# Optimization experiments

Hardware: AMD Instinct MI355X
Metric: run time of the kernel (lower is better)

The kernel has to match this reference:

```python
"""Hybrid autoregressive decoder trunk (DEPTH layers).

Each layer (pre-RMSNorm before every sub-layer, plain residual adds):
  1. h += 1/2 * SwiGLU_1(norm(h))                        (macaron first half-step)
  2. h += W_out [ S5-SSM group | Diff-attention group ]   (parallel head groups reading one
     normalised input through ONE combined input projection; outputs concatenated)
  3. h += CrossAttn(norm(h), norm(mem))                   (4 heads into 256 memory tokens)
  4. h += 1/2 * SwiGLU_2(norm(h))                        (macaron second half-step)
final RMSNorm.

Inputs: x (BATCH, SEQ, D_MODEL), mem (BATCH, MEM_LEN, D_MODEL), per-layer parameters stacked
along a leading DEPTH axis, one T5 relative-bias table (NUM_BUCKETS, DIFF_HEADS) shared by all layers.
Output: (BATCH, SEQ, D_MODEL).
"""
import math
import jax, jax.numpy as jnp
from jax import lax


D_MODEL = 1024
BATCH = 4
SEQ = 8192
DEPTH = 2

MEM_LEN = 256
SSM_WIDTH = D_MODEL // 2
SSM_GROUP = 16
SSM_GROUPS = SSM_WIDTH // SSM_GROUP
SSM_STATE = 64
DIFF_WIDTH = D_MODEL - SSM_WIDTH
DIFF_HEADS = 4
DIFF_V_DIM = DIFF_WIDTH // DIFF_HEADS
DIFF_QK_DIM = DIFF_V_DIM // 2
MIX_WIDTH = SSM_WIDTH + DIFF_WIDTH
IN_PROJ_WIDTH = SSM_WIDTH + 3 * DIFF_WIDTH
XATTN_HEADS = 4
XATTN_HEAD_DIM = D_MODEL // XATTN_HEADS
D_FF = ((8 * D_MODEL // 3 + 127) // 128) * 128
NUM_BUCKETS = 32
MAX_DISTANCE = 128
Q_BLOCK = 128
EPS = 1e-6


def rms_norm(x, gain):
    x32 = x.astype(jnp.float32)
    y = x32 * lax.rsqrt(jnp.mean(x32 * x32, axis=-1, keepdims=True) + EPS)
    return (y * gain.astype(jnp.float32)).astype(x.dtype)


def swiglu(x, w_gate, w_up, w_down):
    return (jax.nn.silu(x @ w_gate) * (x @ w_up)) @ w_down


def rel_bucket(rel):
    """T5 unidirectional bucket of distance rel = q_pos - k_pos (negative -> bucket 0, masked later)."""
    n = jnp.maximum(rel, 0)
    max_exact = NUM_BUCKETS // 2
    n_f = jnp.maximum(n, 1).astype(jnp.float32)
    large = max_exact + (jnp.log(n_f / max_exact) / math.log(MAX_DISTANCE / max_exact)
                         * (NUM_BUCKETS - max_exact)).astype(jnp.int32)
    large = jnp.minimum(large, NUM_BUCKETS - 1)
    return jnp.where(n < max_exact, n, large)


def s5_scan(u, lam_re, lam_im, b_re, b_im, c_re, c_im, d, log_dt):
    """u: (B, L, G, H) real. Complex diagonal state (G, P) per group, ZOH discretisation.
    Returns Re(C state) + D * u, shape (B, L, G, H), float32."""
    f32 = jnp.float32
    u32 = u.astype(f32)
    lam = lax.complex(jnp.minimum(lam_re.astype(f32), -1e-4), lam_im.astype(f32))
    dt = jnp.exp(log_dt.astype(f32))[:, None]
    lam_bar = jnp.exp(lam * dt)
    b = lax.complex(b_re.astype(f32), b_im.astype(f32))
    b_bar = ((lam_bar - 1.0) / lam)[:, :, None] * b
    bu = jnp.einsum('gph,blgh->blgp', b_bar, u32.astype(jnp.complex64))
    a = jnp.broadcast_to(lam_bar, (1, u.shape[1]) + lam_bar.shape)

    def combine(e_i, e_j):
        a_i, b_i = e_i
        a_j, b_j = e_j
        return a_j * a_i, a_j * b_i + b_j

    _, states = lax.associative_scan(combine, (a, bu), axis=1)
    c = lax.complex(c_re.astype(f32), c_im.astype(f32))
    return jnp.real(jnp.einsum('ghp,blgp->blgh', c, states)) + d.astype(f32) * u32


def diff_attention(q, k, v, lam, rel_bias):
    """Causal differential attention swept over 128-query blocks.
    q, k: (B, L, H, 2, dqk); v: (B, L, H, dv); lam scalar; rel_bias (NUM_BUCKETS, H)."""
    f32 = jnp.float32
    B, L = q.shape[0], q.shape[1]
    nb = L // Q_BLOCK
    scale = DIFF_QK_DIM ** -0.5
    k32 = k.astype(f32)
    v32 = v.astype(f32)
    q_blocks = q.astype(f32).reshape(B, nb, Q_BLOCK, DIFF_HEADS, 2, DIFF_QK_DIM).transpose(1, 0, 2, 3, 4, 5)
    starts = jnp.arange(nb, dtype=jnp.int32) * Q_BLOCK
    k_pos = jnp.arange(L, dtype=jnp.int32)
    table = rel_bias.astype(f32)

    def block(args):
        qb, start = args
        rel = (start + jnp.arange(Q_BLOCK, dtype=jnp.int32))[:, None] - k_pos[None, :]
        bias = table[rel_bucket(rel)].transpose(2, 0, 1)
        s = jnp.einsum('bqhmd,bkhmd->bhmqk', qb, k32) * scale + bias[None, :, None]
        s = jnp.where(rel >= 0, s, -jnp.inf)
        p = jax.nn.softmax(s, axis=-1)
        a = p[:, :, 0] - lam * p[:, :, 1]
        return jnp.einsum('bhqk,bkhe->bqhe', a, v32)

    out = lax.map(block, (q_blocks, starts))
    return out.transpose(1, 0, 2, 3, 4).reshape(B, L, DIFF_HEADS, DIFF_V_DIM)


def hybrid_mixer(u, w_in, lam_re, lam_im, b_re, b_im, c_re, c_im, d, log_dt, w_glu, b_glu,
                 ssm_out_norm, lq1, lk1, lq2, lk2, subln, w_out, rel_bias, lam_init):
    f32 = jnp.float32
    B, L, _ = u.shape
    z = u @ w_in
    o0 = SSM_WIDTH
    ssm_in = z[..., :o0].reshape(B, L, SSM_GROUPS, SSM_GROUP)
    q = z[..., o0:o0 + DIFF_WIDTH].reshape(B, L, DIFF_HEADS, 2, DIFF_QK_DIM)
    k = z[..., o0 + DIFF_WIDTH:o0 + 2 * DIFF_WIDTH].reshape(B, L, DIFF_HEADS, 2, DIFF_QK_DIM)
    v = z[..., o0 + 2 * DIFF_WIDTH:].reshape(B, L, DIFF_HEADS, DIFF_V_DIM)

    y = s5_scan(ssm_in, lam_re, lam_im, b_re, b_im, c_re, c_im, d, log_dt).reshape(B, L, SSM_WIDTH)
    y = jax.nn.gelu(y).astype(u.dtype) @ w_glu + b_glu
    y_val, y_gate = jnp.split(y, 2, axis=-1)
    y_ssm = rms_norm(y_val * jax.nn.sigmoid(y_gate), ssm_out_norm)

    lam = (jnp.exp(jnp.sum(lq1.astype(f32) * lk1.astype(f32)))
           - jnp.exp(jnp.sum(lq2.astype(f32) * lk2.astype(f32))) + lam_init)
    o = diff_attention(q, k, v, lam, rel_bias)
    o = rms_norm(o, subln) * (1.0 - lam_init)
    y_attn = o.reshape(B, L, DIFF_WIDTH).astype(u.dtype)

    return jnp.concatenate([y_ssm.astype(u.dtype), y_attn], axis=-1) @ w_out


def memory_cross_attention(hq, m, wq, wkv, wo):
    f32 = jnp.float32
    B, L, _ = hq.shape
    q = (hq @ wq).reshape(B, L, XATTN_HEADS, XATTN_HEAD_DIM)
    kv = (m @ wkv).reshape(B, m.shape[1], 2, XATTN_HEADS, XATTN_HEAD_DIM)
    s = jnp.einsum('bqhd,bkhd->bhqk', q.astype(f32), kv[:, :, 0].astype(f32)) * XATTN_HEAD_DIM ** -0.5
    p = jax.nn.softmax(s, axis=-1)
    o = jnp.einsum('bhqk,bkhd->bqhd', p, kv[:, :, 1].astype(f32)).astype(hq.dtype)
    return o.reshape(B, L, D_MODEL) @ wo


def setup_inputs(seed: int = 0) -> dict:
    key = jax.random.key(seed)
    ks = jax.random.split(key, 40)
    f32 = jnp.float32

    def nrm(k, shape, scale):
        return jax.random.normal(k, shape, f32) * scale

    def gain(k, shape):
        return 1.0 + 0.01 * jax.random.normal(k, shape, f32)

    Lr, D, F, G, P, H = DEPTH, D_MODEL, D_FF, SSM_GROUPS, SSM_STATE, SSM_GROUP
    lam_im0 = jnp.broadcast_to(math.pi * jnp.arange(P, dtype=f32), (Lr, G, P))
    return {
        "x": nrm(ks[0], (BATCH, SEQ, D), 1.0),
        "mem": nrm(ks[1], (BATCH, MEM_LEN, D), 1.0),
        "rel_bias": nrm(ks[2], (NUM_BUCKETS, DIFF_HEADS), 0.5),
        "ffn1_norm": gain(ks[3], (Lr, D)),
        "ffn1_w_gate": nrm(ks[4], (Lr, D, F), D ** -0.5),
        "ffn1_w_up": nrm(ks[5], (Lr, D, F), D ** -0.5),
        "ffn1_w_down": nrm(ks[6], (Lr, F, D), F ** -0.5),
        "mix_norm": gain(ks[7], (Lr, D)),
        "w_in": nrm(ks[8], (Lr, D, IN_PROJ_WIDTH), D ** -0.5),
        "ssm_lambda_re": -0.5 + 0.01 * jax.random.normal(ks[9], (Lr, G, P), f32),
        "ssm_lambda_im": lam_im0 + 0.01 * jax.random.normal(ks[10], (Lr, G, P), f32),
        "ssm_b_re": nrm(ks[11], (Lr, G, P, H), (2.0 * H) ** -0.5),
        "ssm_b_im": nrm(ks[12], (Lr, G, P, H), (2.0 * H) ** -0.5),
        "ssm_c_re": nrm(ks[13], (Lr, G, H, P), (2.0 * P) ** -0.5),
        "ssm_c_im": nrm(ks[14], (Lr, G, H, P), (2.0 * P) ** -0.5),
        "ssm_d": nrm(ks[15], (Lr, G, H), 1.0),
        "ssm_log_dt": jax.random.uniform(ks[16], (Lr, G), f32, math.log(1e-3), math.log(1e-1)),
        "ssm_w_glu": nrm(ks[17], (Lr, SSM_WIDTH, 2 * SSM_WIDTH), SSM_WIDTH ** -0.5),
        "ssm_b_glu": nrm(ks[18], (Lr, 2 * SSM_WIDTH), 0.01),
        "ssm_out_norm": gain(ks[19], (Lr, SSM_WIDTH)),
        "diff_lambda_q1": nrm(ks[20], (Lr, DIFF_QK_DIM), 0.1),
        "diff_lambda_k1": nrm(ks[21], (Lr, DIFF_QK_DIM), 0.1),
        "diff_lambda_q2": nrm(ks[22], (Lr, DIFF_QK_DIM), 0.1),
        "diff_lambda_k2": nrm(ks[23], (Lr, DIFF_QK_DIM), 0.1),
        "diff_subln": gain(ks[24], (Lr, DIFF_V_DIM)),
        "w_out": nrm(ks[25], (Lr, MIX_WIDTH, D), MIX_WIDTH ** -0.5),
        "xattn_norm": gain(ks[26], (Lr, D)),
        "mem_norm": gain(ks[27], (Lr, D)),
        "xattn_wq": nrm(ks[28], (Lr, D, D), D ** -0.5),
        "xattn_wkv": nrm(ks[29], (Lr, D, 2 * D), D ** -0.5),
        "xattn_wo": nrm(ks[30], (Lr, D, D), D ** -0.5),
        "ffn2_norm": gain(ks[31], (Lr, D)),
        "ffn2_w_gate": nrm(ks[32], (Lr, D, F), D ** -0.5),
        "ffn2_w_up": nrm(ks[33], (Lr, D, F), D ** -0.5),
        "ffn2_w_down": nrm(ks[34], (Lr, F, D), F ** -0.5),
        "final_norm": gain(ks[35], (D,)),
    }


def reference(x, mem, rel_bias, ffn1_norm, ffn1_w_gate, ffn1_w_up, ffn1_w_down, mix_norm, w_in,
              ssm_lambda_re, ssm_lambda_im, ssm_b_re, ssm_b_im, ssm_c_re, ssm_c_im, ssm_d,
              ssm_log_dt, ssm_w_glu, ssm_b_glu, ssm_out_norm, diff_lambda_q1, diff_lambda_k1,
              diff_lambda_q2, diff_lambda_k2, diff_subln, w_out, xattn_norm, mem_norm, xattn_wq,
              xattn_wkv, xattn_wo, ffn2_norm, ffn2_w_gate, ffn2_w_up, ffn2_w_down, final_norm):
    h = x
    for l in range(DEPTH):
        lam_init = 0.8 - 0.6 * math.exp(-0.3 * l)
        h = h + 0.5 * swiglu(rms_norm(h, ffn1_norm[l]), ffn1_w_gate[l], ffn1_w_up[l], ffn1_w_down[l])
        h = h + hybrid_mixer(rms_norm(h, mix_norm[l]), w_in[l], ssm_lambda_re[l], ssm_lambda_im[l],
                             ssm_b_re[l], ssm_b_im[l], ssm_c_re[l], ssm_c_im[l], ssm_d[l],
                             ssm_log_dt[l], ssm_w_glu[l], ssm_b_glu[l], ssm_out_norm[l],
                             diff_lambda_q1[l], diff_lambda_k1[l], diff_lambda_q2[l],
                             diff_lambda_k2[l], diff_subln[l], w_out[l], rel_bias, lam_init)
        h = h + memory_cross_attention(rms_norm(h, xattn_norm[l]), rms_norm(mem, mem_norm[l]),
                                       xattn_wq[l], xattn_wkv[l], xattn_wo[l])
        h = h + 0.5 * swiglu(rms_norm(h, ffn2_norm[l]), ffn2_w_gate[l], ffn2_w_up[l], ffn2_w_down[l])
    return rms_norm(h, final_norm)
```

## Files before the change

kernel.hip:

```cpp
#include <hip/hip_runtime.h>
#include <hip/hip_cooperative_groups.h>
#include <cstdio>
#include <cstdint>
namespace cg = cooperative_groups;

#define LAS __attribute__((address_space(3)))
typedef unsigned short bf16_t;
typedef short bf16x8 __attribute__((ext_vector_type(8)));
typedef float f32x4 __attribute__((ext_vector_type(4)));
typedef float f32x2 __attribute__((ext_vector_type(2)));
typedef unsigned u32x4 __attribute__((ext_vector_type(4)));
typedef unsigned u32x2 __attribute__((ext_vector_type(2)));
typedef __bf16 bf16x2_t __attribute__((ext_vector_type(2)));

#ifndef PROBE
#define PROBE 0
#endif
#ifndef ATT_VAR
#define ATT_VAR 0
#endif
#ifndef DEBUG_CHECK
#define DEBUG_CHECK 0
#endif

constexpr int D = 1024, BATCH = 4, SEQ = 8192, T = BATCH * SEQ, DEPTH = 2, MEM = 256, FF = 2816;
constexpr int SSMW = 512, NG = 32, NP = 64, CH = 32  , NCH = SEQ / CH  , UPW = 640  ;
constexpr float EPS = 1e-6f, LOG2E = 1.4426950408889634f;

constexpr size_t MiB = 1u << 20;
constexpr size_t WS_CTL = 0;
constexpr size_t WS_SS = 466 * MiB;
constexpr size_t WS_SSM_SS = WS_SS + 9 * (size_t)T * 64;
constexpr size_t WS_SMALL = 3 * MiB;
constexpr size_t WS_MEMN = 4 * MiB;
constexpr size_t WS_KX = 8 * MiB;
constexpr size_t WS_VXT = 12 * MiB;
constexpr size_t WS_W = 16 * MiB, W_LAYER = 76 * MiB;
constexpr size_t W_GU1 = 0, W_D1 = 11 * MiB, W_GU2 = 16 * MiB + MiB / 2, W_D2 = 27 * MiB + MiB / 2, W_IN = 33 * MiB, W_GLU = 37 * MiB, W_OUT = 38 * MiB,
                 W_Q = 40 * MiB, W_KV = 42 * MiB, W_O = 46 * MiB, W_BM = 48 * MiB, W_MT = 56 * MiB;
constexpr size_t WS_HB = WS_W + 2 * W_LAYER;
constexpr size_t WS_AR = WS_HB + 64 * MiB;
constexpr size_t AR_UP = 0, AR_Q = 40 * MiB, AR_K = 72 * MiB, AR_VT = 104 * MiB, AR_Y = 136 * MiB, AR_MIX = 168 * MiB;
constexpr size_t AR_QX = 0, AR_P = 64 * MiB, AR_OX = 128 * MiB, AR_HID = 0;
constexpr size_t WS_END = WS_SSM_SS + 2 * (size_t)T * 64;

constexpr int LDS_BYTES = 155648;
constexpr int LDS_RED = 131072; constexpr int LDS_XB = 131072 + 8192;
constexpr int LDS_RS = 131072 + 8192 + 256, RS_MAX_UNITS = 12;

struct Args { const float* in[36]; float* out; unsigned char* ws; };
typedef const __attribute__((address_space(4))) Args* KArgsP;
#define KARGS() ({ KArgsP _p = (KArgsP)__builtin_amdgcn_kernarg_segment_ptr(); asm volatile("" : "+s"(_p)); _p; })

__device__ __forceinline__ unsigned cvtpk(float lo, float hi) { f32x2 v = {lo, hi}; bf16x2_t b = __builtin_convertvector(v, bf16x2_t); return __builtin_bit_cast(unsigned, b); }
__device__ __forceinline__ float bf2f(bf16_t x) { return __uint_as_float((unsigned)x << 16); }
__device__ __forceinline__ float wave_sum(float v) {
#pragma unroll
    for (int o = 1; o < 64; o <<= 1) v += __shfl_xor(v, o);
    return v;
}
__device__ __forceinline__ float fq_sum(float v) { v += __shfl_xor(v, 16); v += __shfl_xor(v, 32); return v; }
__device__ __forceinline__ float max3f(float a, float b, float c) { float r; asm("v_max3_f32 %0, %1, %2, %3" : "=v"(r) : "v"(a), "v"(b), "v"(c)); return r; }
__device__ __forceinline__ float max2f(float a, float b) { float r; asm("v_max_f32_e32 %0, %1, %2" : "=v"(r) : "v"(a), "v"(b)); return r; }
__device__ __forceinline__ float xl_max(float v) {
    u32x2 r = __builtin_amdgcn_permlane32_swap(__float_as_uint(v), __float_as_uint(v), false, false); v = max2f(__uint_as_float(r[0]), __uint_as_float(r[1]));
    r = __builtin_amdgcn_permlane16_swap(__float_as_uint(v), __float_as_uint(v), false, false); return max2f(__uint_as_float(r[0]), __uint_as_float(r[1]));
}
__device__ __forceinline__ float fq_max(float v) { v = fmaxf(v, __shfl_xor(v, 16)); v = fmaxf(v, __shfl_xor(v, 32)); return v; }
__device__ __forceinline__ u32x4 pack8(f32x4 a, f32x4 b) { u32x4 w; w.x = cvtpk(a[0], a[1]); w.y = cvtpk(a[2], a[3]); w.z = cvtpk(b[0], b[1]); w.w = cvtpk(b[2], b[3]); return w; }
__device__ __forceinline__ float fast_exp2(float x) { return __builtin_amdgcn_exp2f(x); }
__device__ __forceinline__ float fast_rcp(float x) { return __builtin_amdgcn_rcpf(x); }
__device__ __forceinline__ float sigmoidf_(float x) { return fast_rcp(1.f + fast_exp2(-x * LOG2E)); }


__device__ __forceinline__ float ss_sum16(const float* ss16, int row) {
    const f32x4* p = (const f32x4*)(ss16 + (size_t)row * 16); const f32x4 a = p[0], b = p[1], c = p[2], d = p[3];
    return (((a[0] + a[1]) + (a[2] + a[3])) + ((b[0] + b[1]) + (b[2] + b[3]))) + (((c[0] + c[1]) + (c[2] + c[3])) + ((d[0] + d[1]) + (d[2] + d[3])));
}
#define XB_TMO      128
#define XB_XCNT(j)  (256  + 64 * (j))
#define XB_XSUB(j)  (1280 + 64 * (j))
#define XB_XGEN(j)  (2304 + 64 * (j))
#define XB_TOP      3328
#define XB_TOPGEN   3392
#define XCD_BAR_WORDS 3456
#define XB_SPIN_CAP (1u << 22)
__device__ __forceinline__ unsigned xb_ld(unsigned* p)              { return __hip_atomic_load(p, __ATOMIC_RELAXED, __HIP_MEMORY_SCOPE_AGENT); }
__device__ __forceinline__ unsigned xb_add(unsigned* p, unsigned v) { return __hip_atomic_fetch_add(p, v, __ATOMIC_RELAXED, __HIP_MEMORY_SCOPE_AGENT); }
__device__ __forceinline__ unsigned xb_xcc_id() { return (unsigned)__builtin_amdgcn_s_getreg((3 << 11) | 20) & 0xFu; }
#define XB_SPIN(cond, bar) do { unsigned _sp = 0; while (cond) { __builtin_amdgcn_s_sleep(1); \
    if ((++_sp & 255u) == 0u) { if (xb_ld(&(bar)[XB_TMO])) break; if (_sp > XB_SPIN_CAP) { atomicAdd(&(bar)[XB_TMO], 1u); break; } } } } while (0)
struct XcdBarrier { unsigned* bar; unsigned x; volatile LAS unsigned* st; };
__device__ __forceinline__ XcdBarrier xcd_barrier_post(unsigned* bar, volatile LAS unsigned* st) {
    XcdBarrier b; b.bar = bar; b.x = xb_xcc_id(); b.st = st;
    if (threadIdx.x == 0) (void)xb_add(&bar[XB_XCNT(b.x)], 1u);
    return b;
}
__device__ __forceinline__ void xcd_barrier_complete(unsigned* bar, unsigned x, unsigned& nloc, unsigned& nx) {
    const unsigned G = gridDim.x * gridDim.y * gridDim.z;
    unsigned sum, cnt, mine, sp = 0u;
    for (;;) {
        sum = 0u; cnt = 0u; mine = 0u;
#pragma unroll
        for (unsigned j = 0; j < 16; ++j) { const unsigned c = xb_ld(&bar[XB_XCNT(j)]); sum += c; cnt += (c > 0u) ? 1u : 0u; mine = (j == x) ? c : mine; }
        if (sum == G) break;
        __builtin_amdgcn_s_sleep(1);
        if ((++sp & 255u) == 0u) { if (xb_ld(&bar[XB_TMO])) break; if (sp > XB_SPIN_CAP) { atomicAdd(&bar[XB_TMO], 1u); break; } }
    }
    nloc = mine > 0u ? mine : 1u; nx = cnt > 0u ? cnt : 1u;
}
__device__ __forceinline__ void xcd_barrier(const XcdBarrier& b) {
    asm volatile("s_waitcnt vmcnt(0)" ::: "memory");
    __syncthreads();
    if (threadIdx.x == 0) {
        unsigned* bar = b.bar;
        __builtin_amdgcn_s_waitcnt(0);
        unsigned nloc = b.st[0], nx = b.st[1];
        if (nloc == 0u) { xcd_barrier_complete(bar, b.x, nloc, nx); b.st[0] = nloc; b.st[1] = nx; }
        const unsigned old = xb_add(&bar[XB_XSUB(b.x)], 1u);
        const unsigned gen = old / nloc;
        if (old + 1u == (gen + 1u) * nloc) {
            __builtin_amdgcn_fence(__ATOMIC_RELEASE, "agent");
            asm volatile("s_waitcnt vmcnt(0)" ::: "memory");
            const unsigned og = xb_add(&bar[XB_TOP], 1u);
            const unsigned tg = og / nx;
            if (og + 1u == (tg + 1u) * nx) xb_add(&bar[XB_TOPGEN], 1u);
            else XB_SPIN(xb_ld(&bar[XB_TOPGEN]) == tg, bar);
            __builtin_amdgcn_fence(__ATOMIC_ACQUIRE, "agent");
            xb_add(&bar[XB_XGEN(b.x)], 1u);
            asm volatile("s_waitcnt vmcnt(0)" ::: "memory");
        } else {
            XB_SPIN(xb_ld(&bar[XB_XGEN(b.x)]) == gen, bar);
            __builtin_amdgcn_fence(__ATOMIC_ACQUIRE, "agent");
            asm volatile("s_waitcnt vmcnt(0)" ::: "memory");
        }
    }
    __syncthreads();
}

constexpr int BM = 256, BK = 64, HALF = 128, HTB = HALF * BK * 2, NXCD = 8, WGM = 8;
__host__ __device__ __forceinline__ int lds_byte(int r, int c) { const int st = (r >> 4) * 2 + (c >> 5), rr = r & 15, cc = c & 31, ob = rr * 64 + cc * 2; return st * 1024 + (ob ^ (((ob >> 9) & 1) << 5)); }
__host__ __device__ __forceinline__ void stage_rc(int b, int& R, int& C) { const int st = b / 1024, sb = b % 1024, swz = sb ^ (((sb >> 9) & 1) << 5); R = (st >> 1) * 16 + swz / 64; C = (st & 1) * 32 + (swz % 64) / 2; }
__host__ __device__ __forceinline__ int perm32(int rho) { const int n = rho >> 4, i = rho & 15; return 8 * (i >> 2) + 4 * n + (i & 3); }

struct Unit { int pm, pn, bz, ui; unsigned a_off, b_off; };

struct StdSched {
    int nM, nN, nwg, G, c, lda, ldb;
    __device__ void init(int M, int N, int G_, int c_, int lda_, int ldb_) { nM = M / BM; nN = N / BM; nwg = nM * nN; G = G_; c = c_; lda = lda_; ldb = ldb_; }
    __device__ bool next(int i, Unit& u) const {
        const long L = (long)i * G + c; if (L >= nwg) return false;
        int wgid = (int)L; { const int q = nwg / NXCD, r = nwg % NXCD, xcd = wgid % NXCD, off = wgid / NXCD; wgid = (xcd < r ? xcd * (q + 1) : r * (q + 1) + (xcd - r) * q) + off; }
        const int nig = WGM * nN, gid = wgid / nig, fm = gid * WGM, gsz = (nM - fm) < WGM ? (nM - fm) : WGM;
        u.pm = fm + ((wgid % nig) % gsz); u.pn = (wgid % nig) / gsz; u.bz = 0;
        u.a_off = (unsigned)(u.pm * BM) * (unsigned)lda; u.b_off = (unsigned)(u.pn * BM) * (unsigned)ldb; return true;
    }
};
struct Ssm1Sched {
    int c;
    __device__ bool next(int i, Unit& u) const {
        if (i > 0 || c >= BATCH * NG) return false;
        u.pm = 0; u.pn = 0; u.bz = c; u.a_off = (unsigned)c * NCH * UPW; u.b_off = (unsigned)(c & 31) * 256 * 512; return true;
    }
};
struct WkvSched {
    int G, c;
    __device__ bool next(int i, Unit& u) const {
        if (c < 128) return false;
        const int L = (c - 128) + i * (G - 128); if (L >= 64) return false;
        const int layer = L >> 5, rem = L & 31; u.pm = rem >> 3; u.pn = rem & 7; u.bz = layer;
        u.a_off = (unsigned)layer * 1024 * 1024 + (unsigned)u.pm * 256 * 1024; u.b_off = (unsigned)layer * (unsigned)(W_LAYER / 2) + (unsigned)u.pn * 256 * 1024; return true;
    }
};
struct Ssm2Sched {
    int G, c;
    __device__ bool next(int i, Unit& u) const {
        const int L = c + i * G; if (L >= 2 * BATCH * NG) return false;
        u.bz = L >> 1; u.pn = L & 1; u.pm = 0; u.a_off = (unsigned)u.bz * NCH * UPW; u.b_off = ((unsigned)(u.bz & 31) * 512 + (unsigned)u.pn * 256) * UPW; return true;
    }
};
struct XaSched {
    int G, c; unsigned bs_b, bs_h;
    __device__ bool next(int i, Unit& u) const {
        const int L = c + i * G; if (L >= 512) return false;
        const int bh = L >> 5; u.pm = L & 31; u.pn = 0; u.bz = bh; const int b = bh >> 2, h = bh & 3;
        u.a_off = ((unsigned)(b * SEQ + u.pm * 256)) * 1024 + h * 256; u.b_off = (unsigned)b * bs_b + (unsigned)h * bs_h; return true;
    }
};

template <class Epi, class Sched, bool ALIGN_EPI>
__device__ __forceinline__ void gemm_phase(LAS unsigned char* lds, const bf16_t* Ab, const bf16_t* Bb, int lda, int ldb, int K, const Sched& S, Epi& E) {
    int tid = threadIdx.x; asm volatile("" : "+v"(tid));
    const int wid = __builtin_amdgcn_readfirstlane(tid >> 6), lane = tid & 63, wr = wid >> 2, wc = wid & 3, fr = lane & 15, fq = lane >> 4;
    const int nt = K / BK;
    unsigned voffA[2], voffB[2]; int aoff, boff;
#define PG8_LANEOFFS(tt) do { _Pragma("unroll") for (int i = 0; i < 2; ++i) { int R, C; stage_rc((tt) * 16 + i * 8192, R, C); const int Rb = (R & ~31) + perm32(R & 31); \
        voffA[i] = (unsigned)(R * lda + C) * 2u; voffB[i] = (unsigned)(Rb * ldb + C) * 2u; } \
        aoff = lds_byte(wr * 64 + ((tt) & 15), (((tt) >> 4) & 3) * 8); boff = lds_byte(wc * 32 + ((tt) & 15), (((tt) >> 4) & 3) * 8); } while (0)
    PG8_LANEOFFS(tid);
    const unsigned kstep = (unsigned)(BK * 2);
    const unsigned hstepA = (unsigned)HALF * lda * 2, hstepB = (unsigned)HALF * ldb * 2;
    const unsigned ldsw = (unsigned)wid * 1024u;
#define PG8_SA(b, h) (((b) * 2 + (h)) * HTB)
#define PG8_SB(b, h) ((4 + (b) * 2 + (h)) * HTB)
#define PG8_STAGE(bufoff, gbase, voff) do { _Pragma("unroll") for (int _i = 0; _i < 2; ++_i) \
        __builtin_amdgcn_global_load_lds((const unsigned*)((const char*)(gbase) + (voff)[_i]), (LAS unsigned*)(lds + (bufoff) + ldsw + _i * 8192), 16, 0, 0); } while (0)
#define PG8_LDA(dst, b, h) do { _Pragma("unroll") for (int m = 0; m < 4; ++m) _Pragma("unroll") for (int k = 0; k < 2; ++k) dst[m][k] = *(const LAS bf16x8*)(lds + PG8_SA(b, h) + aoff + m * 2048 + k * 1024); } while (0)
#define PG8_LDB(dst, b, h) do { _Pragma("unroll") for (int n = 0; n < 2; ++n) _Pragma("unroll") for (int k = 0; k < 2; ++k) dst[n][k] = *(const LAS bf16x8*)(lds + PG8_SB(b, h) + boff + n * 2048 + k * 1024); } while (0)
#define PG8_MMA(ai, bj, At, Bt) do { __builtin_amdgcn_s_setprio(1); _Pragma("unroll") for (int m = 0; m < 4; ++m) _Pragma("unroll") for (int n = 0; n < 2; ++n) _Pragma("unroll") for (int k = 0; k < 2; ++k) \
        acc[ai][bj][m][n] = __builtin_amdgcn_mfma_f32_16x16x32_bf16(Bt[n][k], At[m][k], acc[ai][bj][m][n], 0, 0, 0); __builtin_amdgcn_s_setprio(0); } while (0)
#define PG8_WAIT_V(n) asm volatile("s_waitcnt vmcnt(" #n ")" ::: "memory")
#define PG8_WAIT_L(n) asm volatile("s_waitcnt lgkmcnt(" #n ")" ::: "memory")
#define PG8_BAR __builtin_amdgcn_s_barrier()
#define PG8_SCHED __builtin_amdgcn_sched_barrier(0)
    Unit cur, nxt; int ui = 0;
    if (!S.next(0, cur)) return;
    cur.ui = 0;
    if constexpr (Epi::HAS_RS) {
        LAS float* rst = (LAS float*)(lds + LDS_RS);
        for (int i = (tid >> 8); i < RS_MAX_UNITS; i += 2) { Unit uu; if (!S.next(i, uu)) break; const int row = uu.pm * 256 + (tid & 255); rst[i * 256 + (tid & 255)] = rsqrtf(ss_sum16(E.ss, row) * (1.f / D) + EPS); }
        __syncthreads();
    }
    f32x4 acc[2][2][4][2];
#pragma unroll
    for (int a = 0; a < 2; ++a)
#pragma unroll
        for (int b = 0; b < 2; ++b)
#pragma unroll
            for (int m = 0; m < 4; ++m)
#pragma unroll
                for (int n = 0; n < 2; ++n) acc[a][b][m][n] = (f32x4){0.f, 0.f, 0.f, 0.f};
    bf16x8 At[4][2], B0[2][2], B1[2][2];
    const char* cA = (const char*)(Ab + cur.a_off); const char* cB = (const char*)(Bb + cur.b_off);
    PG8_STAGE(PG8_SB(0, 0), cB, voffB); PG8_STAGE(PG8_SB(0, 1), cB + hstepB, voffB); PG8_STAGE(PG8_SA(0, 0), cA, voffA); PG8_STAGE(PG8_SA(0, 1), cA + hstepA, voffA);
    if (wr == 1) PG8_BAR;
    PG8_WAIT_V(2); PG8_BAR;
    PG8_STAGE(PG8_SB(1, 0), cB + kstep, voffB); PG8_STAGE(PG8_SA(1, 0), cA + kstep, voffA); PG8_STAGE(PG8_SB(1, 1), cB + hstepB + kstep, voffB);
    PG8_WAIT_V(6); PG8_BAR;
    for (;;) {
        const bool has_next = S.next(ui + 1, nxt); nxt.ui = ui + 1;
        const char* nA = has_next ? (const char*)(Ab + nxt.a_off) : cA; const char* nB = has_next ? (const char*)(Bb + nxt.b_off) : cB;
        for (int t = 0; t < nt; t += 2) {
            const bool last = (t == nt - 2);
            const char* a1 = cA + (unsigned)(t + 1) * kstep;
            const char* a2 = last ? nA : cA + (unsigned)(t + 2) * kstep; const char* b2 = last ? nB : cB + (unsigned)(t + 2) * kstep;
            const char* a3 = a2 + kstep; const char* b3 = b2 + kstep;
            PG8_LDB(B0, 0, 0); PG8_LDB(B1, 0, 1); PG8_SCHED; PG8_LDA(At, 0, 0); PG8_STAGE(PG8_SA(1, 1), a1 + hstepA, voffA);
            PG8_WAIT_V(8); PG8_WAIT_L(0); PG8_BAR; PG8_MMA(0, 0, At, B0); PG8_MMA(0, 1, At, B1); PG8_BAR; PG8_SCHED;
            PG8_LDA(At, 0, 1); PG8_STAGE(PG8_SB(0, 0), b2, voffB); PG8_STAGE(PG8_SB(0, 1), b2 + hstepB, voffB); PG8_STAGE(PG8_SA(0, 0), a2, voffA);
            PG8_WAIT_V(8); PG8_WAIT_L(0); PG8_BAR; PG8_MMA(1, 0, At, B0); PG8_MMA(1, 1, At, B1); PG8_BAR; PG8_SCHED;
            PG8_LDB(B0, 1, 0); PG8_LDB(B1, 1, 1); PG8_SCHED; PG8_LDA(At, 1, 0); PG8_STAGE(PG8_SA(0, 1), a2 + hstepA, voffA);
            PG8_WAIT_V(8); PG8_WAIT_L(0); PG8_BAR; PG8_MMA(0, 0, At, B0); PG8_MMA(0, 1, At, B1); PG8_BAR; PG8_SCHED;
            PG8_LDA(At, 1, 1); PG8_STAGE(PG8_SB(1, 0), b3, voffB); PG8_STAGE(PG8_SB(1, 1), b3 + hstepB, voffB); PG8_STAGE(PG8_SA(1, 0), a3, voffA);
            PG8_WAIT_V(8); PG8_WAIT_L(0); PG8_BAR; PG8_MMA(1, 0, At, B0); PG8_MMA(1, 1, At, B1); PG8_BAR; PG8_SCHED;
        }
        if constexpr (ALIGN_EPI) { if (wr == 0) PG8_BAR; }
        if constexpr (!Epi::AFTER_DRAIN) { int t2 = threadIdx.x; asm volatile("" : "+v"(t2)); E(acc, cur, wr, wc, t2 & 15, (t2 >> 4) & 3); }
        if (!has_next) break;
#pragma unroll
        for (int a = 0; a < 2; ++a)
#pragma unroll
            for (int b = 0; b < 2; ++b)
#pragma unroll
                for (int m = 0; m < 4; ++m)
#pragma unroll
                    for (int n = 0; n < 2; ++n) acc[a][b][m][n] = (f32x4){0.f, 0.f, 0.f, 0.f};
        cur = nxt; cA = nA; cB = nB; ++ui;
        { int t3 = threadIdx.x; asm volatile("" : "+v"(t3)); PG8_LANEOFFS(t3); }
        if constexpr (ALIGN_EPI) { if (wr == 1) PG8_BAR; }
    }
    PG8_WAIT_V(0);
    if constexpr (!ALIGN_EPI) { if (wr == 0) PG8_BAR; }
    PG8_BAR;
    if constexpr (Epi::AFTER_DRAIN) { E.fused(acc, cur, wr, wc, fr, fq, lds, wid, lane); }
#undef PG8_LANEOFFS
#undef PG8_SA
#undef PG8_SB
#undef PG8_STAGE
#undef PG8_LDA
#undef PG8_LDB
#undef PG8_MMA
#undef PG8_WAIT_V
#undef PG8_WAIT_L
#undef PG8_BAR
#undef PG8_SCHED
}

typedef f32x4 (&AccRef)[2][2][4][2];

struct EpiFfnUp {
    static constexpr bool AFTER_DRAIN = false, HAS_RS = true;
    bf16_t* H; const float* ss; const LAS float* rst;
    __device__ __forceinline__ void operator()(AccRef acc, const Unit& u, int wr, int wc, int fr, int fq) const {
#pragma unroll
        for (int ai = 0; ai < 2; ++ai)
#pragma unroll
            for (int m = 0; m < 4; ++m) {
                const int row = u.pm * 256 + ai * 128 + wr * 64 + m * 16 + fr;
                const float rs = rst[u.ui * 256 + ai * 128 + wr * 64 + m * 16 + fr];
                f32x4 o[2];
#pragma unroll
                for (int n = 0; n < 2; ++n)
#pragma unroll
                    for (int j = 0; j < 4; ++j) { const float g = acc[ai][0][m][n][j] * rs, up = acc[ai][1][m][n][j] * rs; o[n][j] = g * sigmoidf_(g) * up; }
                *(u32x4*)(H + (size_t)row * FF + u.pn * 128 + wc * 32 + 8 * fq) = pack8(o[0], o[1]);
            }
    }
};
struct EpiResid {
    static constexpr bool AFTER_DRAIN = false, HAS_RS = false;
    bf16_t* hb; float* ssn; float scale;
    __device__ __forceinline__ void operator()(AccRef acc, const Unit& u, int wr, int wc, int fr, int fq) const {
#pragma unroll
        for (int ai = 0; ai < 2; ++ai) {
            u32x4 ow[4][2];
#pragma unroll
            for (int m = 0; m < 4; ++m)
#pragma unroll
                for (int bj = 0; bj < 2; ++bj)
                    ow[m][bj] = *(const u32x4*)(hb + (size_t)(u.pm * 256 + ai * 128 + wr * 64 + m * 16 + fr) * D + u.pn * 256 + bj * 128 + wc * 32 + 8 * fq);
            __builtin_amdgcn_sched_barrier(0);
#pragma unroll
            for (int m = 0; m < 4; ++m) {
                const int row = u.pm * 256 + ai * 128 + wr * 64 + m * 16 + fr; float part = 0.f;
#pragma unroll
                for (int bj = 0; bj < 2; ++bj) {
                    const size_t idx = (size_t)row * D + u.pn * 256 + bj * 128 + wc * 32 + 8 * fq;
                    const u32x4 o4 = ow[m][bj];
                    f32x4 v0, v1;
                    v0[0] = __uint_as_float(o4.x << 16); v0[1] = __uint_as_float(o4.x & 0xffff0000u); v0[2] = __uint_as_float(o4.y << 16); v0[3] = __uint_as_float(o4.y & 0xffff0000u);
                    v1[0] = __uint_as_float(o4.z << 16); v1[1] = __uint_as_float(o4.z & 0xffff0000u); v1[2] = __uint_as_float(o4.w << 16); v1[3] = __uint_as_float(o4.w & 0xffff0000u);
                    v0 = v0 + acc[ai][bj][m][0] * scale; v1 = v1 + acc[ai][bj][m][1] * scale;
                    *(u32x4*)(hb + idx) = pack8(v0, v1);
                    part += (v0[0] * v0[0] + v0[1] * v0[1]) + (v0[2] * v0[2] + v0[3] * v0[3]) + (v1[0] * v1[0] + v1[1] * v1[1]) + (v1[2] * v1[2] + v1[3] * v1[3]);
                }
                part = fq_sum(part);
                if (fq == 0) ssn[(size_t)row * 16 + u.pn * 4 + wc] = part;
            }
            __builtin_amdgcn_sched_barrier(0);
        }
    }
};
struct EpiWin {
    static constexpr bool AFTER_DRAIN = false, HAS_RS = true;
    unsigned char* arp; const float* ss; const LAS float* rst;
    __device__ __forceinline__ void operator()(AccRef acc, const Unit& u, int wr, int wc, int fr, int fq) const {
        bf16_t* up = (bf16_t*)(arp + AR_UP); bf16_t* qb = (bf16_t*)(arp + AR_Q); bf16_t* kb = (bf16_t*)(arp + AR_K); bf16_t* vt = (bf16_t*)(arp + AR_VT);
        const int sel = u.pn >> 1;
#pragma unroll
        for (int ai = 0; ai < 2; ++ai)
#pragma unroll
            for (int m = 0; m < 4; ++m) {
                const int row = u.pm * 256 + ai * 128 + wr * 64 + m * 16 + fr;
                float rs = rst[u.ui * 256 + ai * 128 + wr * 64 + m * 16 + fr];
                if (sel == 1) rs *= 0.125f * LOG2E;
                const int b = row >> 13, t = row & (SEQ - 1);
#pragma unroll
                for (int bj = 0; bj < 2; ++bj) {
                    const int c = (u.pn & 1) * 256 + bj * 128 + wc * 32 + 8 * fq;
                    const f32x4 v0 = acc[ai][bj][m][0] * rs, v1 = acc[ai][bj][m][1] * rs;
                    if (sel == 0) { const int g = c >> 4, hi0 = c & 15;
                        *(u32x4*)(up + ((size_t)((b * NG + g) * NCH + (t >> 5))) * UPW + (t & 31) * 16 + hi0) = pack8(v0, v1);
                    } else if (sel == 1) { *(u32x4*)(qb + (size_t)row * 512 + c) = pack8(v0, v1);
                    } else if (sel == 2) { *(u32x4*)(kb + (size_t)row * 512 + c) = pack8(v0, v1);
                    } else { const int h = c >> 7, dv = c & 127; bf16_t* p = vt + ((size_t)((b * 4 + h) * 128 + dv)) * SEQ + t;
                        const u32x4 w = pack8(v0, v1);
                        p[0] = (bf16_t)(w.x & 0xffff); p[SEQ] = (bf16_t)(w.x >> 16); p[2 * SEQ] = (bf16_t)(w.y & 0xffff); p[3 * SEQ] = (bf16_t)(w.y >> 16);
                        p[4 * SEQ] = (bf16_t)(w.z & 0xffff); p[5 * SEQ] = (bf16_t)(w.z >> 16); p[6 * SEQ] = (bf16_t)(w.w & 0xffff); p[7 * SEQ] = (bf16_t)(w.w >> 16);
                    }
                }
            }
    }
};
__device__ __forceinline__ float gelu_tanh(float x) { const float z = 0.7978845608028654f * (x + 0.044715f * x * x * x); return x * fast_rcp(1.f + fast_exp2(-2.f * LOG2E * z)); }
struct EpiSsm2 {
    static constexpr bool AFTER_DRAIN = false, HAS_RS = false;
    bf16_t* yb;
    __device__ __forceinline__ void operator()(AccRef acc, const Unit& u, int wr, int wc, int fr, int fq) const {
        const int b = u.bz >> 5, g = u.bz & 31;
#pragma unroll
        for (int ai = 0; ai < 2; ++ai)
#pragma unroll
            for (int m = 0; m < 4; ++m) {
                const int ch = ai * 128 + wr * 64 + m * 16 + fr;
#pragma unroll
                for (int bj = 0; bj < 2; ++bj) {
                    const int cc = u.pn * 256 + bj * 128 + wc * 32 + 8 * fq, t = cc >> 4, ho0 = cc & 15;
                    f32x4 v0, v1;
#pragma unroll
                    for (int j = 0; j < 4; ++j) { v0[j] = gelu_tanh(acc[ai][bj][m][0][j]); v1[j] = gelu_tanh(acc[ai][bj][m][1][j]); }
                    *(u32x4*)(yb + ((size_t)(b * SEQ + ch * CH + t)) * 512 + g * 16 + ho0) = pack8(v0, v1);
                }
            }
    }
};
struct EpiGlu {
    static constexpr bool AFTER_DRAIN = false, HAS_RS = false;
    bf16_t* mix; const float* bglu; float* ssq;
    __device__ __forceinline__ void operator()(AccRef acc, const Unit& u, int wr, int wc, int fr, int fq) const {
        const int c0 = u.pn * 128 + wc * 32 + 8 * fq;
        const f32x4 bv0 = *(const f32x4*)(bglu + c0), bv1 = *(const f32x4*)(bglu + c0 + 4), bg0 = *(const f32x4*)(bglu + 512 + c0), bg1 = *(const f32x4*)(bglu + 512 + c0 + 4);
#pragma unroll
        for (int ai = 0; ai < 2; ++ai)
#pragma unroll
            for (int m = 0; m < 4; ++m) {
                const int row = u.pm * 256 + ai * 128 + wr * 64 + m * 16 + fr;
                f32x4 o0, o1; float part = 0.f;
#pragma unroll
                for (int j = 0; j < 4; ++j) {
                    o0[j] = (acc[ai][0][m][0][j] + bv0[j]) * sigmoidf_(acc[ai][1][m][0][j] + bg0[j]);
                    o1[j] = (acc[ai][0][m][1][j] + bv1[j]) * sigmoidf_(acc[ai][1][m][1][j] + bg1[j]);
                    part += o0[j] * o0[j] + o1[j] * o1[j];
                }
                *(u32x4*)(mix + (size_t)row * D + c0) = pack8(o0, o1);
                part = fq_sum(part);
                if (fq == 0) ssq[(size_t)row * 16 + u.pn * 4 + wc] = part;
            }
    }
};
struct EpiWq {
    static constexpr bool AFTER_DRAIN = false, HAS_RS = true;
    bf16_t* O; const float* ss; float mul; const LAS float* rst;
    __device__ __forceinline__ void operator()(AccRef acc, const Unit& u, int wr, int wc, int fr, int fq) const {
#pragma unroll
        for (int ai = 0; ai < 2; ++ai)
#pragma unroll
            for (int m = 0; m < 4; ++m) {
                const int row = u.pm * 256 + ai * 128 + wr * 64 + m * 16 + fr;
                const float rs = rst[u.ui * 256 + ai * 128 + wr * 64 + m * 16 + fr] * mul;
#pragma unroll
                for (int bj = 0; bj < 2; ++bj)
                    *(u32x4*)(O + (size_t)row * D + u.pn * 256 + bj * 128 + wc * 32 + 8 * fq) = pack8(acc[ai][bj][m][0] * rs, acc[ai][bj][m][1] * rs);
            }
    }
};
struct EpiWkv {
    static constexpr bool AFTER_DRAIN = false, HAS_RS = false;
    bf16_t *kx, *vxt;
    __device__ __forceinline__ void operator()(AccRef acc, const Unit& u, int wr, int wc, int fr, int fq) const {
        const size_t lo = (size_t)u.bz * 1024 * 1024;
#pragma unroll
        for (int ai = 0; ai < 2; ++ai)
#pragma unroll
            for (int m = 0; m < 4; ++m) {
                const int row = u.pm * 256 + ai * 128 + wr * 64 + m * 16 + fr;
#pragma unroll
                for (int bj = 0; bj < 2; ++bj) {
                    const int col = u.pn * 256 + bj * 128 + wc * 32 + 8 * fq;
                    const u32x4 w = pack8(acc[ai][bj][m][0], acc[ai][bj][m][1]);
                    if (u.pn < 4) *(u32x4*)(kx + lo + (size_t)row * 1024 + col) = w;
                    else { const int c2 = col - 1024, h = c2 >> 8, d = c2 & 255, b = row >> 8, mm = row & 255;
                        bf16_t* p = vxt + lo + ((size_t)((b * 4 + h) * 256 + d)) * 256 + mm;
                        p[0] = (bf16_t)(w.x & 0xffff); p[256] = (bf16_t)(w.x >> 16); p[512] = (bf16_t)(w.y & 0xffff); p[768] = (bf16_t)(w.y >> 16);
                        p[1024] = (bf16_t)(w.z & 0xffff); p[1280] = (bf16_t)(w.z >> 16); p[1536] = (bf16_t)(w.w & 0xffff); p[1792] = (bf16_t)(w.w >> 16); }
                }
            }
    }
};
struct EpiSoftmax {
    static constexpr bool AFTER_DRAIN = false, HAS_RS = false;
    bf16_t* P; LAS float* red;
    __device__ __forceinline__ void operator()(AccRef acc, const Unit& u, int wr, int wc, int fr, int fq) const {
        const int b = u.bz >> 2, h = u.bz & 3;
        float mx[2][4];
#pragma unroll
        for (int ai = 0; ai < 2; ++ai)
#pragma unroll
            for (int m = 0; m < 4; ++m) {
                float v = -INFINITY;
#pragma unroll
                for (int bj = 0; bj < 2; ++bj)
#pragma unroll
                    for (int n = 0; n < 2; ++n)
#pragma unroll
                        for (int j = 0; j < 4; ++j) v = fmaxf(v, acc[ai][bj][m][n][j]);
                v = fq_max(v);
                const int rl = ai * 128 + wr * 64 + m * 16 + fr;
                if (fq == 0) red[rl * 4 + wc] = v;
            }
        asm volatile("s_waitcnt lgkmcnt(0)" ::: "memory"); __builtin_amdgcn_s_barrier(); asm volatile("" ::: "memory");
#pragma unroll
        for (int ai = 0; ai < 2; ++ai)
#pragma unroll
            for (int m = 0; m < 4; ++m) {
                const int rl = ai * 128 + wr * 64 + m * 16 + fr;
                const f32x4 r4 = *(const LAS f32x4*)(red + rl * 4);
                const float M = fmaxf(fmaxf(r4[0], r4[1]), fmaxf(r4[2], r4[3]));
                float s = 0.f;
#pragma unroll
                for (int bj = 0; bj < 2; ++bj)
#pragma unroll
                    for (int n = 0; n < 2; ++n)
#pragma unroll
                        for (int j = 0; j < 4; ++j) { const float p = fast_exp2(acc[ai][bj][m][n][j] - M); acc[ai][bj][m][n][j] = p; s += p; }
                s = fq_sum(s);
                if (fq == 0) red[1024 + rl * 4 + wc] = s;
            }
        asm volatile("s_waitcnt lgkmcnt(0)" ::: "memory"); __builtin_amdgcn_s_barrier(); asm volatile("" ::: "memory");
#pragma unroll
        for (int ai = 0; ai < 2; ++ai)
#pragma unroll
            for (int m = 0; m < 4; ++m) {
                const int rl = ai * 128 + wr * 64 + m * 16 + fr;
                const f32x4 r4 = *(const LAS f32x4*)(red + 1024 + rl * 4);
                const float inv = 1.f / ((r4[0] + r4[1]) + (r4[2] + r4[3]));
                const size_t row = (size_t)b * SEQ + u.pm * 256 + rl;
#pragma unroll
                for (int bj = 0; bj < 2; ++bj)
                    *(u32x4*)(P + row * D + h * 256 + bj * 128 + wc * 32 + 8 * fq) = pack8(acc[ai][bj][m][0] * inv, acc[ai][bj][m][1] * inv);
            }
    }
};
struct EpiNull {
    static constexpr bool AFTER_DRAIN = false, HAS_RS = false;
    float* sink;
    __device__ __forceinline__ void operator()(AccRef acc, const Unit& u, int wr, int wc, int fr, int fq) const {
        float t = 0.f;
#pragma unroll
        for (int ai = 0; ai < 2; ++ai)
#pragma unroll
            for (int bj = 0; bj < 2; ++bj)
#pragma unroll
                for (int m = 0; m < 4; ++m)
#pragma unroll
                    for (int n = 0; n < 2; ++n) t += acc[ai][bj][m][n][0] + acc[ai][bj][m][n][1] + acc[ai][bj][m][n][2] + acc[ai][bj][m][n][3];
        if (t == 12345.678f) sink[u.pm] = t;
    }
};
struct EpiPV {
    static constexpr bool AFTER_DRAIN = false, HAS_RS = false;
    bf16_t* O;
    __device__ __forceinline__ void operator()(AccRef acc, const Unit& u, int wr, int wc, int fr, int fq) const {
        const int b = u.bz >> 2, h = u.bz & 3;
#pragma unroll
        for (int ai = 0; ai < 2; ++ai)
#pragma unroll
            for (int m = 0; m < 4; ++m) {
                const size_t row = (size_t)b * SEQ + u.pm * 256 + ai * 128 + wr * 64 + m * 16 + fr;
#pragma unroll
                for (int bj = 0; bj < 2; ++bj)
                    *(u32x4*)(O + row * D + h * 256 + bj * 128 + wc * 32 + 8 * fq) = pack8(acc[ai][bj][m][0], acc[ai][bj][m][1]);
            }
    }
};
struct EpiSsm1 {
    static constexpr bool AFTER_DRAIN = true, HAS_RS = false;
    bf16_t* up; const float *lam_re, *lam_im, *log_dt;
    __device__ __forceinline__ void operator()(AccRef, const Unit&, int, int, int, int) const {}
    __device__ __forceinline__ void fused(AccRef acc, const Unit& u, int wr, int wc, int fr, int fq, LAS unsigned char* lds, int wid, int lane) const {
        LAS float* L = (LAS float*)lds;
#pragma unroll
        for (int ai = 0; ai < 2; ++ai)
#pragma unroll
            for (int m = 0; m < 4; ++m) {
                const int rl = ai * 128 + wr * 64 + m * 16 + fr;
#pragma unroll
                for (int n = 0; n < 2; ++n) { const int col = wc * 32 + 8 * fq + 4 * n; *(LAS f32x4*)(L + rl * 128 + (col ^ ((rl & 15) << 3))) = acc[ai][0][m][n]; }
            }
        __syncthreads();
        if (wid == 0) {
            const int g = u.bz & 31, p = lane;
            const float dt = expf(log_dt[g]) * (float)CH;
            const float lr = fminf(lam_re[g * NP + p], -1e-4f), li = lam_im[g * NP + p];
            const float mag = expf(lr * dt); float sn, cs; sincosf(li * dt, &sn, &cs);
            const float ar = mag * cs, aim = mag * sn;
            float xr = 0.f, xi = 0.f;
            unsigned* dst = (unsigned*)(up + (size_t)u.bz * NCH * UPW + 512) + p;
            for (int c = 0; c < NCH; ++c) {
                dst[(size_t)c * (UPW / 2)] = cvtpk(xr, xi);
                const f32x2 l2 = *(const LAS f32x2*)(L + c * 128 + ((2 * p) ^ ((c & 15) << 3)));
                const float nr = ar * xr - aim * xi + l2[0], ni = ar * xi + aim * xr + l2[1];
                xr = nr; xi = ni;
            }
        }
        __syncthreads();
    }
};

struct GainSpec { const float* g1; const float* g2; float g2s; };
__device__ __forceinline__ float gain_of(const GainSpec& gs, int k) {
    if (!gs.g1) return 1.f;
    if (gs.g2 && k >= 512) return gs.g2[(k - 512) & 127] * gs.g2s;
    return gs.g1[k];
}
__device__ __forceinline__ void transpose_item(const float* W, int K, int N, bf16_t* WT, bool il, int nh, int hb, const GainSpec gs, LAS float* scr, int item, int lane) {
    const int nblk = N / 32, kb = item / nblk, nb = item % nblk, k0 = 64 * kb, n0 = 32 * nb;
    float tv[32];
#pragma unroll
    for (int i = 0; i < 32; ++i) { const int kk = 2 * i + (lane >> 5); tv[i] = W[(size_t)(k0 + kk) * N + n0 + (lane & 31)]; }
#pragma unroll
    for (int i = 0; i < 32; ++i) { const int kk = 2 * i + (lane >> 5); scr[kk * 33 + (lane & 31)] = tv[i] * gain_of(gs, k0 + kk); }
    asm volatile("s_waitcnt lgkmcnt(0)" ::: "memory");
    const int c = lane & 7;
#pragma unroll
    for (int j = 0; j < 4; ++j) { const int n = (lane >> 3) + 8 * j; const LAS float* s = scr + (8 * c) * 33 + n;
        u32x4 o; o.x = cvtpk(s[0 * 33], s[1 * 33]); o.y = cvtpk(s[2 * 33], s[3 * 33]); o.z = cvtpk(s[4 * 33], s[5 * 33]); o.w = cvtpk(s[6 * 33], s[7 * 33]);
        int row = n0 + n; if (il) { const int jj = row % nh, half = hb + row / nh; row = (jj >> 7) * 256 + half * 128 + (jj & 127); }
        *(u32x4*)(WT + (size_t)row * K + k0 + 8 * c) = o; }
    asm volatile("s_waitcnt lgkmcnt(0)" ::: "memory");
}

__device__ __forceinline__ void ssm_matrices(KArgsP a, int l, int g, LAS unsigned char* lds, bf16_t* Bm, bf16_t* Mt) {
    int tid = threadIdx.x; asm volatile("" : "+v"(tid));
    LAS f32x2* lamtab = (LAS f32x2*)lds;
    LAS f32x2* cc = (LAS f32x2*)(lds + 16896);
    LAS f32x2* bb = (LAS f32x2*)(lds + 16896 + 8192);
    LAS float* Kt = (LAS float*)(lds + 16896 + 16384);
    const float* lam_re = a->in[9] + (size_t)(l * NG + g) * NP; const float* lam_im = a->in[10] + (size_t)(l * NG + g) * NP;
    const float* b_re = a->in[11] + (size_t)(l * NG + g) * NP * 16; const float* b_im = a->in[12] + (size_t)(l * NG + g) * NP * 16;
    const float* c_re = a->in[13] + (size_t)(l * NG + g) * 16 * NP; const float* c_im = a->in[14] + (size_t)(l * NG + g) * 16 * NP;
    const float* dd = a->in[15] + (size_t)(l * NG + g) * 16;
    const float dt = expf(a->in[16][l * NG + g]);
    for (int idx = tid; idx < 33 * 64; idx += 512) { const int tau = idx >> 6, p = idx & 63;
        const float lr = fminf(lam_re[p], -1e-4f), li = lam_im[p]; const float zr = lr * dt * (float)tau, zi = li * dt * (float)tau;
        const float mag = expf(zr); float sn, cs; sincosf(zi, &sn, &cs); lamtab[idx] = (f32x2){mag * cs, mag * sn}; }
    for (int idx = tid; idx < 1024; idx += 512) {
        cc[idx] = (f32x2){c_re[idx], c_im[idx]};
        const int p = idx >> 4;
        const float lr = fminf(lam_re[p], -1e-4f), li = lam_im[p]; const float mag = expf(lr * dt); float sn, cs; sincosf(li * dt, &sn, &cs);
        const float ar = mag * cs - 1.f, ai = mag * sn, den = 1.f / (lr * lr + li * li);
        const float qr = (ar * lr + ai * li) * den, qi = (ai * lr - ar * li) * den;
        const float br = b_re[idx], bi = b_im[idx];
        bb[idx] = (f32x2){qr * br - qi * bi, qr * bi + qi * br};
    }
    __syncthreads();
    for (int idx = tid; idx < 32 * 256; idx += 512) { const int tau = idx >> 8, ho = (idx >> 4) & 15, hi = idx & 15; float s = 0.f;
        for (int p = 0; p < NP; ++p) { const f32x2 c = cc[ho * 64 + p], lm = lamtab[tau * 64 + p], b = bb[p * 16 + hi];
            const float wr_ = c[0] * lm[0] - c[1] * lm[1], wi_ = c[0] * lm[1] + c[1] * lm[0]; s += wr_ * b[0] - wi_ * b[1]; }
        if (tau == 0 && ho == hi) s += dd[ho];
        Kt[idx] = s; }
    __syncthreads();
    for (int ch = tid; ch < 512 * 80; ch += 512) { const int n = ch / 80, kc = ch % 80, t = n >> 4, ho = n & 15, k0 = kc * 8; float v[8];
        if (k0 < 512) { const int s = k0 >> 4, hi0 = k0 & 15;
#pragma unroll
            for (int j = 0; j < 8; ++j) v[j] = (s <= t) ? Kt[(t - s) * 256 + ho * 16 + hi0 + j] : 0.f;
        } else { const int p0 = (k0 - 512) >> 1;
#pragma unroll
            for (int j = 0; j < 4; ++j) { const f32x2 c = cc[ho * 64 + p0 + j], lm = lamtab[(t + 1) * 64 + p0 + j];
                v[2 * j] = c[0] * lm[0] - c[1] * lm[1]; v[2 * j + 1] = -(c[0] * lm[1] + c[1] * lm[0]); } }
        u32x4 o; o.x = cvtpk(v[0], v[1]); o.y = cvtpk(v[2], v[3]); o.z = cvtpk(v[4], v[5]); o.w = cvtpk(v[6], v[7]);
        *(u32x4*)(Mt + (size_t)n * UPW + k0) = o; }
    for (int ch = tid; ch < 256 * 64; ch += 512) { const int n = ch >> 6, k0 = (ch & 63) * 8; float v[8];
        if (n < 128) { const int p = n >> 1, ri = n & 1, s = k0 >> 4, hi0 = k0 & 15; const f32x2 lm = lamtab[(CH - 1 - s) * 64 + p];
#pragma unroll
            for (int j = 0; j < 8; ++j) { const f32x2 b = bb[p * 16 + hi0 + j]; v[j] = ri ? (lm[0] * b[1] + lm[1] * b[0]) : (lm[0] * b[0] - lm[1] * b[1]); }
        } else {
#pragma unroll
            for (int j = 0; j < 8; ++j) v[j] = 0.f; }
        u32x4 o; o.x = cvtpk(v[0], v[1]); o.y = cvtpk(v[2], v[3]); o.z = cvtpk(v[4], v[5]); o.w = cvtpk(v[6], v[7]);
        *(u32x4*)(Bm + (size_t)n * 512 + k0) = o; }
    __syncthreads();
}

__device__ __forceinline__ void prologue(KArgsP a, LAS unsigned char* lds, int G) {
    unsigned char* ws = a->ws;
    int tid = threadIdx.x; asm volatile("" : "+v"(tid));
    const int lane = tid & 63, wave = tid >> 6, bid = blockIdx.x;
    for (int it = bid; it < DEPTH * NG; it += G) { const int l = it >> 5, g = it & 31;
        ssm_matrices(a, l, g, lds, (bf16_t*)(ws + WS_W + l * W_LAYER + W_BM) + (size_t)g * 256 * 512, (bf16_t*)(ws + WS_W + l * W_LAYER + W_MT) + (size_t)g * 512 * UPW); }
    if (bid == 0) {
        float* sm = (float*)(ws + WS_SMALL);
        if (tid < 128) { const int l = tid >> 6, i = tid & 63;
            const float d1 = wave_sum(a->in[20][l * 64 + i] * a->in[21][l * 64 + i]), d2 = wave_sum(a->in[22][l * 64 + i] * a->in[23][l * 64 + i]);
            if (i == 0) sm[l] = expf(d1) - expf(d2) + (0.8f - 0.6f * expf(-0.3f * (float)l)); }
        for (int idx = tid; idx < 4 * 132; idx += 512) { const int h = idx / 132, n = idx % 132; int bk;
            if (n < 16) bk = n; else { const float nf = (float)n; int lg = 16 + (int)(logf(nf / 16.f) / 2.0794415416798357f * 16.f); bk = lg < 31 ? lg : 31; }
            sm[16 + idx] = a->in[2][bk * 4 + h] * LOG2E; }
    }
    { LAS float* scr = (LAS float*)(lds + wave * 16384);
      const int gw = bid * 8 + wave, NGW = G * 8;
      const int nssm = (G > DEPTH * NG) ? DEPTH * NG : 0;
      for (int it = (bid - nssm) * 8 + wave; bid >= nssm && it < DEPTH * 12288; it += (G - nssm) * 8) {
          const int l = it / 12288; int r = it % 12288; unsigned char* wl = ws + WS_W + l * W_LAYER;
          const GainSpec none{nullptr, nullptr, 0.f};
          if (r < 1408) { transpose_item(a->in[4] + (size_t)l * D * FF, D, FF, (bf16_t*)(wl + W_GU1), true, FF, 0, GainSpec{a->in[3] + l * D, nullptr, 0.f}, scr, r, lane); continue; } r -= 1408;
          if (r < 1408) { transpose_item(a->in[5] + (size_t)l * D * FF, D, FF, (bf16_t*)(wl + W_GU1), true, FF, 1, GainSpec{a->in[3] + l * D, nullptr, 0.f}, scr, r, lane); continue; } r -= 1408;
          if (r < 1408) { transpose_item(a->in[6] + (size_t)l * FF * D, FF, D, (bf16_t*)(wl + W_D1), false, 1, 0, none, scr, r, lane); continue; } r -= 1408;
          if (r < 1408) { transpose_item(a->in[32] + (size_t)l * D * FF, D, FF, (bf16_t*)(wl + W_GU2), true, FF, 0, GainSpec{a->in[31] + l * D, nullptr, 0.f}, scr, r, lane); continue; } r -= 1408;
          if (r < 1408) { transpose_item(a->in[33] + (size_t)l * D * FF, D, FF, (bf16_t*)(wl + W_GU2), true, FF, 1, GainSpec{a->in[31] + l * D, nullptr, 0.f}, scr, r, lane); continue; } r -= 1408;
          if (r < 1408) { transpose_item(a->in[34] + (size_t)l * FF * D, FF, D, (bf16_t*)(wl + W_D2), false, 1, 0, none, scr, r, lane); continue; } r -= 1408;
          if (r < 1024) { transpose_item(a->in[8] + (size_t)l * D * 2048, D, 2048, (bf16_t*)(wl + W_IN), false, 1, 0, GainSpec{a->in[7] + l * D, nullptr, 0.f}, scr, r, lane); continue; } r -= 1024;
          if (r < 256) { transpose_item(a->in[17] + (size_t)l * 512 * 1024, 512, 1024, (bf16_t*)(wl + W_GLU), true, 512, 0, none, scr, r, lane); continue; } r -= 256;
          if (r < 512) { transpose_item(a->in[25] + (size_t)l * D * D, D, D, (bf16_t*)(wl + W_OUT), false, 1, 0, GainSpec{a->in[19] + l * 512, a->in[24] + l * 128, 1.f - (0.8f - 0.6f * expf(-0.3f * (float)l))}, scr, r, lane); continue; } r -= 512;
          if (r < 512) { transpose_item(a->in[28] + (size_t)l * D * D, D, D, (bf16_t*)(wl + W_Q), false, 1, 0, GainSpec{a->in[26] + l * D, nullptr, 0.f}, scr, r, lane); continue; } r -= 512;
          if (r < 1024) { transpose_item(a->in[29] + (size_t)l * D * 2048, D, 2048, (bf16_t*)(wl + W_KV), false, 1, 0, none, scr, r, lane); continue; } r -= 1024;
          transpose_item(a->in[30] + (size_t)l * D * D, D, D, (bf16_t*)(wl + W_O), false, 1, 0, none, scr, r, lane);
      }
      for (int row = gw; row < T + DEPTH * BATCH * MEM; row += NGW) {
          const bool ismem = row >= T; const int mr = row - T, l = mr >> 10, mrow = mr & 1023;
          const float* src = ismem ? a->in[1] + (size_t)mrow * D : a->in[0] + (size_t)row * D;
          f32x4 v[4]; float s = 0.f;
#pragma unroll
          for (int j = 0; j < 4; ++j) { v[j] = *((const f32x4*)src + lane + 64 * j); s += (v[j][0] * v[j][0] + v[j][1] * v[j][1]) + (v[j][2] * v[j][2] + v[j][3] * v[j][3]); }
          s = wave_sum(s);
          if (!ismem) { if (lane < 16) ((float*)(ws + WS_SS))[(size_t)row * 16 + lane] = lane == 0 ? s : 0.f;
#pragma unroll
              for (int j = 0; j < 4; ++j) *((u32x2*)(ws + WS_HB + (size_t)row * D * 2) + lane + 64 * j) = (u32x2){cvtpk(v[j][0], v[j][1]), cvtpk(v[j][2], v[j][3])};
          } else { const float rs = rsqrtf(s * (1.f / D) + EPS); const float* gn = a->in[27] + l * D;
#pragma unroll
              for (int j = 0; j < 4; ++j) { const f32x4 gg = *((const f32x4*)gn + lane + 64 * j);
                  *((u32x2*)(ws + WS_MEMN + ((size_t)l * 1024 + mrow) * D * 2) + lane + 64 * j) = (u32x2){cvtpk(v[j][0] * rs * gg[0], v[j][1] * rs * gg[1]), cvtpk(v[j][2] * rs * gg[2], v[j][3] * rs * gg[3])}; }
          }
      }
    }
}

constexpr int AT_KROW = 256, AT_VROW = 128, AT_KBUF = 64 * AT_KROW, AT_VBUF = 128 * AT_VROW;
constexpr int AT_NBUF = 3, AT_K0 = 0, AT_V0 = AT_NBUF * AT_KBUF, AT_BIAS = AT_V0 + AT_NBUF * AT_VBUF;

__device__ __forceinline__ void at_pv(LAS unsigned char* Vb, int r, int g, const bf16x8 (&pfr)[2][2], f32x4 (&o)[2][8], f32x4 (&ol)[2]) {
    bf16x8 vfa[8], vfb[8];
#pragma unroll
    for (int db = 0; db < 4; ++db)
#pragma unroll
        for (int kk = 0; kk < 2; ++kk) vfa[db * 2 + kk] = *(const LAS bf16x8*)(Vb + (db * 16 + r) * AT_VROW + (((kk * 4 + g) ^ (r >> 1)) * 16));
    __builtin_amdgcn_sched_barrier(0);
#pragma unroll
    for (int db = 0; db < 4; ++db)
#pragma unroll
        for (int kk = 0; kk < 2; ++kk) vfb[db * 2 + kk] = *(const LAS bf16x8*)(Vb + ((db + 4) * 16 + r) * AT_VROW + (((kk * 4 + g) ^ (r >> 1)) * 16));
    __builtin_amdgcn_sched_barrier(0);
#pragma unroll
    for (int kk = 0; kk < 2; ++kk) {
#pragma unroll
        for (int db = 0; db < 4; ++db) {
            o[0][db] = __builtin_amdgcn_mfma_f32_16x16x32_bf16(vfa[db * 2 + kk], pfr[0][kk], o[0][db], 0, 0, 0);
            o[1][db] = __builtin_amdgcn_mfma_f32_16x16x32_bf16(vfa[db * 2 + kk], pfr[1][kk], o[1][db], 0, 0, 0); }
        __builtin_amdgcn_sched_barrier(0); }
#pragma unroll
    for (int kk = 0; kk < 2; ++kk) {
#pragma unroll
        for (int db = 0; db < 4; ++db) {
            o[0][db + 4] = __builtin_amdgcn_mfma_f32_16x16x32_bf16(vfb[db * 2 + kk], pfr[0][kk], o[0][db + 4], 0, 0, 0);
            o[1][db + 4] = __builtin_amdgcn_mfma_f32_16x16x32_bf16(vfb[db * 2 + kk], pfr[1][kk], o[1][db + 4], 0, 0, 0); }
        __builtin_amdgcn_sched_barrier(0); }
    { const short one = (short)0x3F80; const bf16x8 ones = {one, one, one, one, one, one, one, one};
#pragma unroll
      for (int kk = 0; kk < 2; ++kk) { ol[0] = __builtin_amdgcn_mfma_f32_16x16x32_bf16(ones, pfr[0][kk], ol[0], 0, 0, 0); ol[1] = __builtin_amdgcn_mfma_f32_16x16x32_bf16(ones, pfr[1][kk], ol[1], 0, 0, 0); } }
    __builtin_amdgcn_sched_barrier(0);
}

__device__ __forceinline__ void at_qk_sm(LAS unsigned char* Kb, const LAS float* biasl, int r, int g, int k0, int qw0, int qrow, float cfar,
                                         const bf16x8 (&qf)[2][2], float (&mrow)[2], f32x4 (&ol)[2], f32x4 (&o)[2][8], bf16x8 (&pfr)[2][2], bool first) {
    f32x4 s[2][4];
    const bool far = (qw0 - (k0 + 63)) >= 128;
    const float cf = far ? cfar : 0.f;
    const float ci0 = first ? cf : cf - mrow[0], ci1 = first ? cf : cf - mrow[1];
    bf16x8 kfa[8], kfb[8];
#pragma unroll
    for (int kb = 0; kb < 4; ++kb)
#pragma unroll
        for (int ks = 0; ks < 2; ++ks) kfa[kb * 2 + ks] = *(const LAS bf16x8*)(Kb + (kb * 16 + r) * AT_KROW + (((ks * 4 + g) ^ r) * 16));
    __builtin_amdgcn_sched_barrier(0);
#pragma unroll
    for (int kb = 0; kb < 4; ++kb)
#pragma unroll
        for (int ks = 0; ks < 2; ++ks) kfb[kb * 2 + ks] = *(const LAS bf16x8*)(Kb + (kb * 16 + r) * AT_KROW + (((8 + ks * 4 + g) ^ r) * 16));
    __builtin_amdgcn_sched_barrier(0);
#pragma unroll
    for (int kb = 0; kb < 4; ++kb) s[0][kb] = __builtin_amdgcn_mfma_f32_16x16x32_bf16(kfa[kb * 2], qf[0][0], (f32x4){ci0, ci0, ci0, ci0}, 0, 0, 0);
    __builtin_amdgcn_sched_barrier(0);
#pragma unroll
    for (int kb = 0; kb < 4; ++kb) s[0][kb] = __builtin_amdgcn_mfma_f32_16x16x32_bf16(kfa[kb * 2 + 1], qf[0][1], s[0][kb], 0, 0, 0);
    __builtin_amdgcn_sched_barrier(0);
#pragma unroll
    for (int kb = 0; kb < 4; ++kb) s[1][kb] = __builtin_amdgcn_mfma_f32_16x16x32_bf16(kfb[kb * 2], qf[1][0], (f32x4){ci1, ci1, ci1, ci1}, 0, 0, 0);
    __builtin_amdgcn_sched_barrier(0);
#pragma unroll
    for (int kb = 0; kb < 4; ++kb) s[1][kb] = __builtin_amdgcn_mfma_f32_16x16x32_bf16(kfb[kb * 2 + 1], qf[1][1], s[1][kb], 0, 0, 0);
    __builtin_amdgcn_sched_barrier(0);
    if (!far) {
        float badd[4][4];
#pragma unroll
        for (int kb = 0; kb < 4; ++kb)
#pragma unroll
            for (int j = 0; j < 4; ++j) { const int key = k0 + (kb >> 1) * 32 + g * 8 + (kb & 1) * 4 + j, dist = qrow - key;
                const int idx = dist < 0 ? 0 : (dist > 128 ? 128 : dist);
                badd[kb][j] = biasl[idx]; }
#pragma unroll
        for (int kb = 0; kb < 4; ++kb)
#pragma unroll
            for (int j = 0; j < 4; ++j) { const int key = k0 + (kb >> 1) * 32 + g * 8 + (kb & 1) * 4 + j;
                const float ad = (qrow >= key) ? badd[kb][j] : -INFINITY;
                s[0][kb][j] += ad; s[1][kb][j] += ad; }
    }
#pragma unroll
    for (int m = 0; m < 2; ++m) {
        float mx = max3f(s[m][0][0], s[m][0][1], s[m][0][2]);
        mx = max3f(mx, s[m][0][3], s[m][1][0]); mx = max3f(mx, s[m][1][1], s[m][1][2]); mx = max3f(mx, s[m][1][3], s[m][2][0]);
        mx = max3f(mx, s[m][2][1], s[m][2][2]); mx = max3f(mx, s[m][2][3], s[m][3][0]); mx = max3f(mx, s[m][3][1], s[m][3][2]); mx = max2f(mx, s[m][3][3]);
        mx = xl_max(mx);
        if (first || __any(mx > 6.0f)) {
            const float delta = first ? mx : fmaxf(mx, 0.f), alpha = first ? 0.f : fast_exp2(-delta);
            mrow[m] = first ? delta : mrow[m] + delta;
            ol[m] = ol[m] * alpha;
#pragma unroll
            for (int db = 0; db < 8; ++db) o[m][db] = o[m][db] * alpha;
#pragma unroll
            for (int kb = 0; kb < 4; ++kb) s[m][kb] = s[m][kb] - delta;
        }
#pragma unroll
        for (int kb = 0; kb < 4; ++kb)
#pragma unroll
            for (int j = 0; j < 4; ++j) s[m][kb][j] = fast_exp2(s[m][kb][j]);
#pragma unroll
        for (int kk = 0; kk < 2; ++kk) { const u32x4 pw = pack8(s[m][2 * kk], s[m][2 * kk + 1]); pfr[m][kk] = __builtin_bit_cast(bf16x8, pw); }
    }
}

__device__ __forceinline__ void attn_qblock(int b, int h, int q0, float lam, LAS unsigned char* lds, const bf16_t* qbuf, const bf16_t* kbuf, const bf16_t* vT, bf16_t* mix, const float* bias_g, bool var) {
    int tid = threadIdx.x; asm volatile("" : "+v"(tid));
    const int lane = tid & 63, w = __builtin_amdgcn_readfirstlane(tid >> 6), r = lane & 15, g = lane >> 4;
    const bool grpB = w >= 4;
    const int qw0 = q0 + w * 16, qrow = qw0 + r;
    LAS float* biasl = (LAS float*)(lds + AT_BIAS);
    __syncthreads();
    if (tid < 129) biasl[tid] = bias_g[h * 132 + tid];
    bf16x8 qf[2][2];
    { const bf16_t* qp = qbuf + ((size_t)(b * SEQ + qrow)) * 512 + h * 128 + g * 8;
#pragma unroll
      for (int m = 0; m < 2; ++m)
#pragma unroll
          for (int ks = 0; ks < 2; ++ks) qf[m][ks] = *(const bf16x8*)(qp + m * 64 + ks * 32); }
    f32x4 o[2][8];
#pragma unroll
    for (int m = 0; m < 2; ++m)
#pragma unroll
        for (int db = 0; db < 8; ++db) o[m][db] = (f32x4){0.f, 0.f, 0.f, 0.f};
    float mrow[2] = {0.f, 0.f};
    f32x4 ol[2] = {(f32x4){0.f, 0.f, 0.f, 0.f}, (f32x4){0.f, 0.f, 0.f, 0.f}};
    bf16x8 pfr[2][2];
#pragma unroll
    for (int m = 0; m < 2; ++m)
#pragma unroll
        for (int kk = 0; kk < 2; ++kk) pfr[m][kk] = (bf16x8){0, 0, 0, 0, 0, 0, 0, 0};
    const int ntiles = (q0 + 128) >> 6;
    unsigned gk[2], lk[2], gv[2], lv[2];
#pragma unroll
    for (int i = 0; i < 2; ++i) { const int c = tid + i * 512;
        { const int key = c >> 4, ch = c & 15, rho = ((key >> 5) * 2 + ((key >> 2) & 1)) * 16 + ((key >> 3) & 3) * 4 + (key & 3); gk[i] = key * 512 + ch * 8; lk[i] = rho * AT_KROW + ((ch ^ (rho & 15)) * 16); }
        { const int dv = c >> 3, ch = c & 7; gv[i] = dv * SEQ + ch * 8; lv[i] = dv * AT_VROW + ((ch ^ ((dv >> 1) & 7)) * 16); } }
    const bf16_t* kbase = kbuf + ((size_t)b * SEQ) * 512 + h * 128;
    const bf16_t* vbase = vT + ((size_t)(b * 4 + h) * 128) * SEQ;
    u32x4 kreg[2], vreg[2];
#pragma unroll
    for (int i = 0; i < 2; ++i) { kreg[i] = *(const u32x4*)(kbase + gk[i]); vreg[i] = *(const u32x4*)(vbase + gv[i]); }
#pragma unroll
    for (int i = 0; i < 2; ++i) { *(LAS u32x4*)(lds + AT_K0 + lk[i]) = kreg[i]; *(LAS u32x4*)(lds + AT_V0 + lv[i]) = vreg[i]; }
    __syncthreads();
    const float cfar = biasl[128];
    int cur = 0; bool pend = false;
    for (int kt = 0; kt < ntiles; ++kt) {
        const int k0 = kt * 64, nxt = (cur == AT_NBUF - 1) ? 0 : cur + 1, prv = (cur == 0) ? AT_NBUF - 1 : cur - 1;
        const bool pf = (kt + 1 < ntiles);
        if (pf) {
#pragma unroll
            for (int i = 0; i < 2; ++i) { kreg[i] = *(const u32x4*)(kbase + (size_t)(k0 + 64) * 512 + gk[i]); vreg[i] = *(const u32x4*)(vbase + (k0 + 64) + gv[i]); } }
        const bool active = (k0 <= qw0 + 15) && !(ATT_VAR == 7 && var && w >= 4);
        if (grpB && pend) at_pv(lds + AT_V0 + prv * AT_VBUF, r, g, pfr, o, ol);
        if (active) at_qk_sm(lds + AT_K0 + cur * AT_KBUF, biasl, r, g, k0, qw0, qrow, cfar, qf, mrow, ol, o, pfr, kt == 0);
        if (!grpB && active) at_pv(lds + AT_V0 + cur * AT_VBUF, r, g, pfr, o, ol);
        pend = active;
        if (pf) {
#pragma unroll
            for (int i = 0; i < 2; ++i) { *(LAS u32x4*)(lds + AT_K0 + nxt * AT_KBUF + lk[i]) = kreg[i]; *(LAS u32x4*)(lds + AT_V0 + nxt * AT_VBUF + lv[i]) = vreg[i]; } }
        __syncthreads();
        cur = nxt;
    }
    if (grpB && pend) { const int prv = (cur == 0) ? AT_NBUF - 1 : cur - 1; at_pv(lds + AT_V0 + prv * AT_VBUF, r, g, pfr, o, ol); }
    const float inv0 = 1.f / ol[0][0], inv1 = lam / ol[1][0];
    float ssq = 0.f;
#pragma unroll
    for (int db = 0; db < 8; ++db)
#pragma unroll
        for (int j = 0; j < 4; ++j) { const float v = o[0][db][j] * inv0 - o[1][db][j] * inv1; o[0][db][j] = v; ssq += v * v; }
    ssq = fq_sum(ssq);
    const float rn = rsqrtf(ssq * (1.f / 128.f) + EPS);
    bf16_t* op = mix + ((size_t)(b * SEQ + qrow)) * D + 512 + h * 128 + g * 4;
#pragma unroll
    for (int db = 0; db < 8; ++db) *(u32x2*)(op + db * 16) = (u32x2){cvtpk(o[0][db][0] * rn, o[0][db][1] * rn), cvtpk(o[0][db][2] * rn, o[0][db][3] * rn)};
}

#if DEBUG_CHECK
__device__ __forceinline__ unsigned hash_u(unsigned x) { x ^= x >> 16; x *= 0x7feb352dU; x ^= x >> 15; x *= 0x846ca68bU; x ^= x >> 16; return x; }
__device__ __forceinline__ void dbg_flag(unsigned* ctl, int id, float got, float ref, float rtol, float atol) {
    const float d = fabsf(got - ref);
    if (!(d <= atol + rtol * fabsf(ref))) atomicAdd(ctl + 64 + id, 1u);
}
#endif

__global__ void __launch_bounds__(512, 2) fwd_kernel(Args a) {
    extern __shared__ __attribute__((aligned(16))) unsigned char lds_raw[];
    LAS unsigned char* lds = (LAS unsigned char*)lds_raw;
    cg::grid_group grid = cg::this_grid();
    const int G = gridDim.x;
#define PH KArgsP ka = KARGS(); int bid = blockIdx.x, G = gridDim.x, tidl = threadIdx.x; asm volatile("" : "+s"(bid), "+s"(G), "+v"(tidl)); const int lane = tidl & 63, wave = tidl >> 6; (void)lane; (void)wave; unsigned char* ws = ka->ws; float* ssb = (float*)(ws + WS_SS); float* ssm_ss = (float*)(ws + WS_SSM_SS); const float* smalls = (const float*)(ws + WS_SMALL); \
    bf16_t* hb = (bf16_t*)(ws + WS_HB); unsigned char* ar = ws + WS_AR; unsigned char* wl = ws + WS_W + l * W_LAYER; float* hbuf = ka->out; \
    (void)ssb; (void)ssm_ss; (void)smalls; (void)hb; (void)ar; (void)wl; (void)hbuf;
    if (threadIdx.x < 2) ((LAS unsigned*)(lds + LDS_XB))[threadIdx.x] = 0u;
    __syncthreads();
    XcdBarrier xbar = xcd_barrier_post((unsigned*)(KARGS()->ws + WS_CTL) + 1024, (volatile LAS unsigned*)(lds + LDS_XB));
    for (int rep = 0; rep < (PROBE == 5 ? 2 : 1); ++rep) prologue(KARGS(), lds, G);
    grid.sync();
#define GSYNC() xcd_barrier(xbar)

    for (int l = 0; l < DEPTH; ++l) {
        if (PROBE == 4) { for (int rep = 0; rep < 10; ++rep) GSYNC(); }
        for (int rep = 0; rep < (PROBE == 2 ? 2 : 1); ++rep)
        { PH StdSched S; S.init(T, 2 * FF, G, bid, D, D); EpiFfnUp E{(bf16_t*)(ar + AR_HID), ssb + (size_t)(4 * l + 0) * T * 16, (const LAS float*)(lds + LDS_RS)};
          gemm_phase<EpiFfnUp, StdSched, true>(lds, hb, (const bf16_t*)(wl + W_GU1), D, D, D, S, E); }
        GSYNC();
        if (PROBE == 6) { PH StdSched S; S.init(T, D, G, bid, FF, FF); EpiNull E{(float*)(ws + WS_CTL + 20000)};
          gemm_phase<EpiNull, StdSched, false>(lds, (const bf16_t*)(ar + AR_HID), (const bf16_t*)(wl + W_D1), FF, FF, FF, S, E); }
        for (int rep = (PROBE == 7 ? 0 : 1); rep < 2; ++rep)
        { PH StdSched S; S.init(T, D, G, bid, FF, FF); EpiResid E{hb, ssb + (size_t)(4 * l + 1) * T * 16, (PROBE == 7 && rep == 0) ? 0.f : 0.5f};
          gemm_phase<EpiResid, StdSched, true>(lds, (const bf16_t*)(ar + AR_HID), (const bf16_t*)(wl + W_D1), FF, FF, FF, S, E); }
        GSYNC();
        for (int rep = 0; rep < (PROBE == 3 ? 2 : 1); ++rep)
        { PH StdSched S; S.init(T, 2048, G, bid, D, D); EpiWin E{ar, ssb + (size_t)(4 * l + 1) * T * 16, (const LAS float*)(lds + LDS_RS)};
          gemm_phase<EpiWin, StdSched, true>(lds, hb, (const bf16_t*)(wl + W_IN), D, D, D, S, E); }
        GSYNC();
        for (int rep = 0; rep < (PROBE == 3 ? 2 : 1); ++rep)
        if ((int)blockIdx.x < 128) { PH Ssm1Sched S{bid}; EpiSsm1 E{(bf16_t*)(ar + AR_UP), ka->in[9] + (size_t)l * NG * NP, ka->in[10] + (size_t)l * NG * NP, ka->in[16] + (size_t)l * NG};
          gemm_phase<EpiSsm1, Ssm1Sched, false>(lds, (const bf16_t*)(ar + AR_UP), (const bf16_t*)(wl + W_BM), UPW, 512, 512, S, E); }
        else if (l == 0) { PH WkvSched S{G, bid}; EpiWkv E{(bf16_t*)(ws + WS_KX), (bf16_t*)(ws + WS_VXT)};
          gemm_phase<EpiWkv, WkvSched, false>(lds, (const bf16_t*)(ws + WS_MEMN), (const bf16_t*)(ws + WS_W + W_KV), D, D, D, S, E); }
        GSYNC();
        for (int rep = 0; rep < (PROBE == 3 ? 2 : 1); ++rep)
        { PH Ssm2Sched S{G, bid}; EpiSsm2 E{(bf16_t*)(ar + AR_Y)};
          gemm_phase<EpiSsm2, Ssm2Sched, false>(lds, (const bf16_t*)(ar + AR_UP), (const bf16_t*)(wl + W_MT), UPW, UPW, UPW, S, E); }
        GSYNC();
        for (int rep = 0; rep < (PROBE == 8 ? 2 : 1); ++rep)
        { PH StdSched S; S.init(T, 1024, G, bid, 512, 512); EpiGlu E{(bf16_t*)(ar + AR_MIX), ka->in[18] + (size_t)l * 1024, ssm_ss + (size_t)l * T * 16};
          gemm_phase<EpiGlu, StdSched, true>(lds, (const bf16_t*)(ar + AR_Y), (const bf16_t*)(wl + W_GLU), 512, 512, 512, S, E); }
        GSYNC();
        { PH const float lam = smalls[l];
          for (int rep = 0; rep < ((PROBE == 1 || ATT_VAR) ? 2 : 1); ++rep)
          for (int uidx = bid; uidx < 512; uidx += G) { const bool var = ATT_VAR && rep == 0;
              int bh = uidx >> 5, j = uidx & 31;
              if (G == 256) { bh = (bid & 7) + 8 * (uidx >> 8); j = bid >> 3; }
              const int b = bh >> 2, h = bh & 3;
              attn_qblock(b, h, j * 128, lam, lds, (const bf16_t*)(ar + AR_Q), (const bf16_t*)(ar + AR_K), (const bf16_t*)(ar + AR_VT), (bf16_t*)(ar + AR_MIX), smalls + 16, var);
              attn_qblock(b, h, (63 - j) * 128, lam, lds, (const bf16_t*)(ar + AR_Q), (const bf16_t*)(ar + AR_K), (const bf16_t*)(ar + AR_VT), (bf16_t*)(ar + AR_MIX), smalls + 16, var); }
          bf16_t* mix = (bf16_t*)(ar + AR_MIX); const float* sq = ssm_ss + (size_t)l * T * 16;
          for (int row = bid * 8 + wave; row < T; row += G * 8) { const float rs = rsqrtf(ss_sum16(sq, row) * (1.f / 512.f) + EPS);
              u32x4* p = (u32x4*)(mix + (size_t)row * D) + lane; u32x4 v = *p;
              v.x = cvtpk(__uint_as_float(v.x << 16) * rs, __uint_as_float(v.x & 0xffff0000u) * rs); v.y = cvtpk(__uint_as_float(v.y << 16) * rs, __uint_as_float(v.y & 0xffff0000u) * rs);
              v.z = cvtpk(__uint_as_float(v.z << 16) * rs, __uint_as_float(v.z & 0xffff0000u) * rs); v.w = cvtpk(__uint_as_float(v.w << 16) * rs, __uint_as_float(v.w & 0xffff0000u) * rs);
              *p = v; } }
        GSYNC();
        for (int rep = (PROBE == 7 ? 0 : 1); rep < 2; ++rep)
        { PH StdSched S; S.init(T, D, G, bid, D, D); EpiResid E{hb, ssb + (size_t)(4 * l + 2) * T * 16, (PROBE == 7 && rep == 0) ? 0.f : 1.f};
          gemm_phase<EpiResid, StdSched, true>(lds, (const bf16_t*)(ar + AR_MIX), (const bf16_t*)(wl + W_OUT), D, D, D, S, E); }
        GSYNC();
        for (int rep = 0; rep < (PROBE == 3 ? 2 : 1); ++rep)
        { PH StdSched S; S.init(T, D, G, bid, D, D); EpiWq E{(bf16_t*)(ar + AR_QX), ssb + (size_t)(4 * l + 2) * T * 16, 0.0625f * LOG2E, (const LAS float*)(lds + LDS_RS)};
          gemm_phase<EpiWq, StdSched, true>(lds, hb, (const bf16_t*)(wl + W_Q), D, D, D, S, E); }
        GSYNC();
        for (int rep = 0; rep < (PROBE == 3 ? 2 : 1); ++rep)
        { PH XaSched S{G, bid, (unsigned)MEM * 1024, 256u}; EpiSoftmax E{(bf16_t*)(ar + AR_P), (LAS float*)(lds + LDS_RED)};
          gemm_phase<EpiSoftmax, XaSched, true>(lds, (const bf16_t*)(ar + AR_QX), (const bf16_t*)(ws + WS_KX) + (size_t)l * 1024 * 1024, D, D, 256, S, E); }
        GSYNC();
        for (int rep = 0; rep < (PROBE == 3 ? 2 : 1); ++rep)
        { PH XaSched S{G, bid, 4u * 65536u, 65536u}; EpiPV E{(bf16_t*)(ar + AR_OX)};
          gemm_phase<EpiPV, XaSched, false>(lds, (const bf16_t*)(ar + AR_P), (const bf16_t*)(ws + WS_VXT) + (size_t)l * 1024 * 1024, D, 256, 256, S, E); }
        GSYNC();
        for (int rep = (PROBE == 7 ? 0 : 1); rep < 2; ++rep)
        { PH StdSched S; S.init(T, D, G, bid, D, D); EpiResid E{hb, ssb + (size_t)(4 * l + 3) * T * 16, (PROBE == 7 && rep == 0) ? 0.f : 1.f};
          gemm_phase<EpiResid, StdSched, true>(lds, (const bf16_t*)(ar + AR_OX), (const bf16_t*)(wl + W_O), D, D, D, S, E); }
        GSYNC();
        for (int rep = 0; rep < (PROBE == 2 ? 2 : 1); ++rep)
        { PH StdSched S; S.init(T, 2 * FF, G, bid, D, D); EpiFfnUp E{(bf16_t*)(ar + AR_HID), ssb + (size_t)(4 * l + 3) * T * 16, (const LAS float*)(lds + LDS_RS)};
          gemm_phase<EpiFfnUp, StdSched, true>(lds, hb, (const bf16_t*)(wl + W_GU2), D, D, D, S, E); }
        GSYNC();
        if (PROBE == 6) { PH StdSched S; S.init(T, D, G, bid, FF, FF); EpiNull E{(float*)(ws + WS_CTL + 20000)};
          gemm_phase<EpiNull, StdSched, false>(lds, (const bf16_t*)(ar + AR_HID), (const bf16_t*)(wl + W_D2), FF, FF, FF, S, E); }
        for (int rep = (PROBE == 7 ? 0 : 1); rep < 2; ++rep)
        { PH StdSched S; S.init(T, D, G, bid, FF, FF); EpiResid E{hb, ssb + (size_t)(4 * l + 4) * T * 16, (PROBE == 7 && rep == 0) ? 0.f : 0.5f};
          gemm_phase<EpiResid, StdSched, true>(lds, (const bf16_t*)(ar + AR_HID), (const bf16_t*)(wl + W_D2), FF, FF, FF, S, E); }
        GSYNC();
    }
    { const int l = 0; PH const float* sq = ssb + (size_t)8 * T * 16; const float* gn = ka->in[35];
      for (int row = bid * 8 + wave; row < T; row += G * 8) { const float rs = rsqrtf(ss_sum16(sq, row) * (1.f / D) + EPS);
#pragma unroll
          for (int j = 0; j < 2; ++j) { const u32x4 w = *((const u32x4*)(hb + (size_t)row * D) + lane + 64 * j);
              const f32x4 g0 = *((const f32x4*)gn + 2 * (lane + 64 * j)), g1 = *((const f32x4*)gn + 2 * (lane + 64 * j) + 1);
              f32x4 v0, v1;
              v0[0] = __uint_as_float(w.x << 16) * rs * g0[0]; v0[1] = __uint_as_float(w.x & 0xffff0000u) * rs * g0[1]; v0[2] = __uint_as_float(w.y << 16) * rs * g0[2]; v0[3] = __uint_as_float(w.y & 0xffff0000u) * rs * g0[3];
              v1[0] = __uint_as_float(w.z << 16) * rs * g1[0]; v1[1] = __uint_as_float(w.z & 0xffff0000u) * rs * g1[1]; v1[2] = __uint_as_float(w.w << 16) * rs * g1[2]; v1[3] = __uint_as_float(w.w & 0xffff0000u) * rs * g1[3];
              f32x4* op = (f32x4*)(hbuf + (size_t)row * D) + 2 * (lane + 64 * j); op[0] = v0; op[1] = v1; } } }
}

extern "C" void kernel_launch(void* const* d_in, const int* in_sizes, int n_in, void* d_out, int out_size, void* d_ws, size_t ws_size, hipStream_t stream) {
    static int grid = 0;
    if (grid == 0) {
        if (n_in != 36 || out_size != T * D || ws_size < WS_END) { fprintf(stderr, "kernel_launch: unexpected problem (n_in %d out %d ws %zu)\n", n_in, out_size, ws_size); grid = -1; return; }
        int dev = 0, cus = 0, per_cu = 0;
        if (hipGetDevice(&dev) != hipSuccess || hipDeviceGetAttribute(&cus, hipDeviceAttributeMultiprocessorCount, dev) != hipSuccess) { grid = -1; return; }
        if (hipFuncSetAttribute((const void*)fwd_kernel, hipFuncAttributeMaxDynamicSharedMemorySize, LDS_BYTES) != hipSuccess) { fprintf(stderr, "hipFuncSetAttribute failed\n"); grid = -1; return; }
        if (hipOccupancyMaxActiveBlocksPerMultiprocessor(&per_cu, (const void*)fwd_kernel, 512, LDS_BYTES) != hipSuccess || per_cu < 1) { fprintf(stderr, "occupancy query: %d\n", per_cu); }
        (void)hipGetLastError();
        grid = cus;
        if (grid != 256) fprintf(stderr, "kernel_launch: %d CUs (expected 256)\n", grid);
    }
    if (grid < 0) return;
    (void)hipMemsetAsync((char*)d_ws + WS_CTL, 0, 32768, stream);
    Args a{};
    for (int i = 0; i < 36; ++i) a.in[i] = (const float*)d_in[i];
    a.out = (float*)d_out; a.ws = (unsigned char*)d_ws;
    void* args[] = {&a};
    hipError_t e = hipLaunchCooperativeKernel((const void*)fwd_kernel, dim3(grid), dim3(512), args, LDS_BYTES, stream);
    if (e != hipSuccess) fprintf(stderr, "cooperative launch failed: %s (grid %d)\n", hipGetErrorString(e), grid);
}
```

Before: 4.478 ms.

## Fuse SSM output rescale into W_out epilogue, parallelize chunk scan, restructure attention tile

Measured after the change: 4.337 ms. 3.2% less time.

```diff
diff --git a/kernel.hip b/kernel.hip
--- a/kernel.hip
+++ b/kernel.hip
@@ -218,7 +218,7 @@
     cur.ui = 0;
     if constexpr (Epi::HAS_RS) {
         LAS float* rst = (LAS float*)(lds + LDS_RS);
-        for (int i = (tid >> 8); i < RS_MAX_UNITS; i += 2) { Unit uu; if (!S.next(i, uu)) break; const int row = uu.pm * 256 + (tid & 255); rst[i * 256 + (tid & 255)] = rsqrtf(ss_sum16(E.ss, row) * (1.f / D) + EPS); }
+        for (int i = (tid >> 8); i < RS_MAX_UNITS; i += 2) { Unit uu; if (!S.next(i, uu)) break; const int row = uu.pm * 256 + (tid & 255); rst[i * 256 + (tid & 255)] = rsqrtf(ss_sum16(E.ss, row) * Epi::RS_INVN + EPS); }
         __syncthreads();
     }
     f32x4 acc[2][2][4][2];
@@ -287,9 +287,11 @@
 }
 
 typedef f32x4 (&AccRef)[2][2][4][2];
+template <bool RS> struct EpiResidT;
+typedef EpiResidT<false> EpiResid;
 
 struct EpiFfnUp {
-    static constexpr bool AFTER_DRAIN = false, HAS_RS = true;
+    static constexpr bool AFTER_DRAIN = false, HAS_RS = true; static constexpr float RS_INVN = 1.f / D;
     bf16_t* H; const float* ss; const LAS float* rst;
     __device__ __forceinline__ void operator()(AccRef acc, const Unit& u, int wr, int wc, int fr, int fq) const {
 #pragma unroll
@@ -307,9 +309,9 @@
             }
     }
 };
-struct EpiResid {
-    static constexpr bool AFTER_DRAIN = false, HAS_RS = false;
-    bf16_t* hb; float* ssn; float scale;
+template <bool RS> struct EpiResidT {
+    static constexpr bool AFTER_DRAIN = false, HAS_RS = RS; static constexpr float RS_INVN = 1.f / 512.f;
+    bf16_t* hb; float* ssn; float scale; const float* ss; const LAS float* rst;
     __device__ __forceinline__ void operator()(AccRef acc, const Unit& u, int wr, int wc, int fr, int fq) const {
 #pragma unroll
         for (int ai = 0; ai < 2; ++ai) {
@@ -323,6 +325,7 @@
 #pragma unroll
             for (int m = 0; m < 4; ++m) {
                 const int row = u.pm * 256 + ai * 128 + wr * 64 + m * 16 + fr; float part = 0.f;
+                const float sc = RS ? scale * rst[u.ui * 256 + ai * 128 + wr * 64 + m * 16 + fr] : scale;
 #pragma unroll
                 for (int bj = 0; bj < 2; ++bj) {
                     const size_t idx = (size_t)row * D + u.pn * 256 + bj * 128 + wc * 32 + 8 * fq;
@@ -330,7 +333,7 @@
                     f32x4 v0, v1;
                     v0[0] = __uint_as_float(o4.x << 16); v0[1] = __uint_as_float(o4.x & 0xffff0000u); v0[2] = __uint_as_float(o4.y << 16); v0[3] = __uint_as_float(o4.y & 0xffff0000u);
                     v1[0] = __uint_as_float(o4.z << 16); v1[1] = __uint_as_float(o4.z & 0xffff0000u); v1[2] = __uint_as_float(o4.w << 16); v1[3] = __uint_as_float(o4.w & 0xffff0000u);
-                    v0 = v0 + acc[ai][bj][m][0] * scale; v1 = v1 + acc[ai][bj][m][1] * scale;
+                    v0 = v0 + acc[ai][bj][m][0] * sc; v1 = v1 + acc[ai][bj][m][1] * sc;
                     *(u32x4*)(hb + idx) = pack8(v0, v1);
                     part += (v0[0] * v0[0] + v0[1] * v0[1]) + (v0[2] * v0[2] + v0[3] * v0[3]) + (v1[0] * v1[0] + v1[1] * v1[1]) + (v1[2] * v1[2] + v1[3] * v1[3]);
                 }
@@ -342,7 +345,7 @@
     }
 };
 struct EpiWin {
-    static constexpr bool AFTER_DRAIN = false, HAS_RS = true;
+    static constexpr bool AFTER_DRAIN = false, HAS_RS = true; static constexpr float RS_INVN = 1.f / D;
     unsigned char* arp; const float* ss; const LAS float* rst;
     __device__ __forceinline__ void operator()(AccRef acc, const Unit& u, int wr, int wc, int fr, int fq) const {
         bf16_t* up = (bf16_t*)(arp + AR_UP); bf16_t* qb = (bf16_t*)(arp + AR_Q); bf16_t* kb = (bf16_t*)(arp + AR_K); bf16_t* vt = (bf16_t*)(arp + AR_VT);
@@ -419,7 +422,7 @@
     }
 };
 struct EpiWq {
-    static constexpr bool AFTER_DRAIN = false, HAS_RS = true;
+    static constexpr bool AFTER_DRAIN = false, HAS_RS = true; static constexpr float RS_INVN = 1.f / D;
     bf16_t* O; const float* ss; float mul; const LAS float* rst;
     __device__ __forceinline__ void operator()(AccRef acc, const Unit& u, int wr, int wc, int fr, int fq) const {
 #pragma unroll
@@ -558,20 +561,29 @@
                 for (int n = 0; n < 2; ++n) { const int col = wc * 32 + 8 * fq + 4 * n; *(LAS f32x4*)(L + rl * 128 + (col ^ ((rl & 15) << 3))) = acc[ai][0][m][n]; }
             }
         __syncthreads();
-        if (wid == 0) {
+        {
             const int g = u.bz & 31, p = lane;
-            const float dt = expf(log_dt[g]) * (float)CH;
+            const float dtc = expf(log_dt[g]) * (float)CH;
             const float lr = fminf(lam_re[g * NP + p], -1e-4f), li = lam_im[g * NP + p];
-            const float mag = expf(lr * dt); float sn, cs; sincosf(li * dt, &sn, &cs);
+            float sn, cs; const float mag = expf(lr * dtc); sincosf(li * dtc, &sn, &cs);
             const float ar = mag * cs, aim = mag * sn;
+            const float mag32 = expf(lr * dtc * 32.f); float sn32, cs32; sincosf(li * dtc * 32.f, &sn32, &cs32);
+            const float br = mag32 * cs32, bim = mag32 * sn32;
+            LAS f32x2* Eb = (LAS f32x2*)(lds + LDS_RED);
+            const int c0 = wid * 32;
             float xr = 0.f, xi = 0.f;
+            for (int c = c0; c < c0 + 32; ++c) {
+                const f32x2 l2 = *(const LAS f32x2*)(L + c * 128 + ((2 * p) ^ ((c & 15) << 3)));
+                const float nr = ar * xr - aim * xi + l2[0], ni = ar * xi + aim * xr + l2[1]; xr = nr; xi = ni; }
+            Eb[wid * 64 + p] = (f32x2){xr, xi};
+            __syncthreads();
+            xr = 0.f; xi = 0.f;
+            for (int v = 0; v < wid; ++v) { const f32x2 e = Eb[v * 64 + p]; const float nr = br * xr - bim * xi + e[0], ni = br * xi + bim * xr + e[1]; xr = nr; xi = ni; }
             unsigned* dst = (unsigned*)(up + (size_t)u.bz * NCH * UPW + 512) + p;
-            for (int c = 0; c < NCH; ++c) {
+            for (int c = c0; c < c0 + 32; ++c) {
                 dst[(size_t)c * (UPW / 2)] = cvtpk(xr, xi);
                 const f32x2 l2 = *(const LAS f32x2*)(L + c * 128 + ((2 * p) ^ ((c & 15) << 3)));
-                const float nr = ar * xr - aim * xi + l2[0], ni = ar * xi + aim * xr + l2[1];
-                xr = nr; xi = ni;
-            }
+                const float nr = ar * xr - aim * xi + l2[0], ni = ar * xi + aim * xr + l2[1]; xr = nr; xi = ni; }
         }
         __syncthreads();
     }
@@ -708,40 +720,8 @@
 constexpr int AT_KROW = 256, AT_VROW = 128, AT_KBUF = 64 * AT_KROW, AT_VBUF = 128 * AT_VROW;
 constexpr int AT_NBUF = 3, AT_K0 = 0, AT_V0 = AT_NBUF * AT_KBUF, AT_BIAS = AT_V0 + AT_NBUF * AT_VBUF;
 
-__device__ __forceinline__ void at_pv(LAS unsigned char* Vb, int r, int g, const bf16x8 (&pfr)[2][2], f32x4 (&o)[2][8], f32x4 (&ol)[2]) {
-    bf16x8 vfa[8], vfb[8];
-#pragma unroll
-    for (int db = 0; db < 4; ++db)
-#pragma unroll
-        for (int kk = 0; kk < 2; ++kk) vfa[db * 2 + kk] = *(const LAS bf16x8*)(Vb + (db * 16 + r) * AT_VROW + (((kk * 4 + g) ^ (r >> 1)) * 16));
-    __builtin_amdgcn_sched_barrier(0);
-#pragma unroll
-    for (int db = 0; db < 4; ++db)
-#pragma unroll
-        for (int kk = 0; kk < 2; ++kk) vfb[db * 2 + kk] = *(const LAS bf16x8*)(Vb + ((db + 4) * 16 + r) * AT_VROW + (((kk * 4 + g) ^ (r >> 1)) * 16));
-    __builtin_amdgcn_sched_barrier(0);
-#pragma unroll
-    for (int kk = 0; kk < 2; ++kk) {
-#pragma unroll
-        for (int db = 0; db < 4; ++db) {
-            o[0][db] = __builtin_amdgcn_mfma_f32_16x16x32_bf16(vfa[db * 2 + kk], pfr[0][kk], o[0][db], 0, 0, 0);
-            o[1][db] = __builtin_amdgcn_mfma_f32_16x16x32_bf16(vfa[db * 2 + kk], pfr[1][kk], o[1][db], 0, 0, 0); }
-        __builtin_amdgcn_sched_barrier(0); }
-#pragma unroll
-    for (int kk = 0; kk < 2; ++kk) {
-#pragma unroll
-        for (int db = 0; db < 4; ++db) {
-            o[0][db + 4] = __builtin_amdgcn_mfma_f32_16x16x32_bf16(vfb[db * 2 + kk], pfr[0][kk], o[0][db + 4], 0, 0, 0);
-            o[1][db + 4] = __builtin_amdgcn_mfma_f32_16x16x32_bf16(vfb[db * 2 + kk], pfr[1][kk], o[1][db + 4], 0, 0, 0); }
-        __builtin_amdgcn_sched_barrier(0); }
-    { const short one = (short)0x3F80; const bf16x8 ones = {one, one, one, one, one, one, one, one};
-#pragma unroll
-      for (int kk = 0; kk < 2; ++kk) { ol[0] = __builtin_amdgcn_mfma_f32_16x16x32_bf16(ones, pfr[0][kk], ol[0], 0, 0, 0); ol[1] = __builtin_amdgcn_mfma_f32_16x16x32_bf16(ones, pfr[1][kk], ol[1], 0, 0, 0); } }
-    __builtin_amdgcn_sched_barrier(0);
-}
-
-__device__ __forceinline__ void at_qk_sm(LAS unsigned char* Kb, const LAS float* biasl, int r, int g, int k0, int qw0, int qrow, float cfar,
-                                         const bf16x8 (&qf)[2][2], float (&mrow)[2], f32x4 (&ol)[2], f32x4 (&o)[2][8], bf16x8 (&pfr)[2][2], bool first) {
+__device__ __forceinline__ void at_tile(LAS unsigned char* Kb, LAS unsigned char* Vb, const LAS float* biasl, int r, int g, int k0, int qw0, int qrow, float cfar,
+                                        const bf16x8 (&qf)[2][2], float (&mrow)[2], f32x4 (&ol)[2], f32x4 (&o)[2][8], bool first) {
     f32x4 s[2][4];
     const bool far = (qw0 - (k0 + 63)) >= 128;
     const float cf = far ? cfar : 0.f;
@@ -759,13 +739,17 @@
     __builtin_amdgcn_sched_barrier(0);
 #pragma unroll
     for (int kb = 0; kb < 4; ++kb) s[0][kb] = __builtin_amdgcn_mfma_f32_16x16x32_bf16(kfa[kb * 2], qf[0][0], (f32x4){ci0, ci0, ci0, ci0}, 0, 0, 0);
-    __builtin_amdgcn_sched_barrier(0);
 #pragma unroll
     for (int kb = 0; kb < 4; ++kb) s[0][kb] = __builtin_amdgcn_mfma_f32_16x16x32_bf16(kfa[kb * 2 + 1], qf[0][1], s[0][kb], 0, 0, 0);
     __builtin_amdgcn_sched_barrier(0);
+    bf16x8 vf[16];
+#pragma unroll
+    for (int db = 0; db < 4; ++db)
+#pragma unroll
+        for (int kk = 0; kk < 2; ++kk) vf[db * 2 + kk] = *(const LAS bf16x8*)(Vb + (db * 16 + r) * AT_VROW + (((kk * 4 + g) ^ (r >> 1)) * 16));
+    __builtin_amdgcn_sched_barrier(0);
 #pragma unroll
     for (int kb = 0; kb < 4; ++kb) s[1][kb] = __builtin_amdgcn_mfma_f32_16x16x32_bf16(kfb[kb * 2], qf[1][0], (f32x4){ci1, ci1, ci1, ci1}, 0, 0, 0);
-    __builtin_amdgcn_sched_barrier(0);
 #pragma unroll
     for (int kb = 0; kb < 4; ++kb) s[1][kb] = __builtin_amdgcn_mfma_f32_16x16x32_bf16(kfb[kb * 2 + 1], qf[1][1], s[1][kb], 0, 0, 0);
     __builtin_amdgcn_sched_barrier(0);
@@ -784,14 +768,18 @@
                 const float ad = (qrow >= key) ? badd[kb][j] : -INFINITY;
                 s[0][kb][j] += ad; s[1][kb][j] += ad; }
     }
+    float mx[2];
 #pragma unroll
     for (int m = 0; m < 2; ++m) {
-        float mx = max3f(s[m][0][0], s[m][0][1], s[m][0][2]);
-        mx = max3f(mx, s[m][0][3], s[m][1][0]); mx = max3f(mx, s[m][1][1], s[m][1][2]); mx = max3f(mx, s[m][1][3], s[m][2][0]);
-        mx = max3f(mx, s[m][2][1], s[m][2][2]); mx = max3f(mx, s[m][2][3], s[m][3][0]); mx = max3f(mx, s[m][3][1], s[m][3][2]); mx = max2f(mx, s[m][3][3]);
-        mx = xl_max(mx);
-        if (first || __any(mx > 6.0f)) {
-            const float delta = first ? mx : fmaxf(mx, 0.f), alpha = first ? 0.f : fast_exp2(-delta);
+        float v = max3f(s[m][0][0], s[m][0][1], s[m][0][2]);
+        v = max3f(v, s[m][0][3], s[m][1][0]); v = max3f(v, s[m][1][1], s[m][1][2]); v = max3f(v, s[m][1][3], s[m][2][0]);
+        v = max3f(v, s[m][2][1], s[m][2][2]); v = max3f(v, s[m][2][3], s[m][3][0]); v = max3f(v, s[m][3][1], s[m][3][2]); v = max2f(v, s[m][3][3]);
+        mx[m] = xl_max(v);
+    }
+    if (first || __any(max2f(mx[0], mx[1]) > 6.0f)) {
+#pragma unroll
+        for (int m = 0; m < 2; ++m) {
+            const float delta = first ? mx[m] : fmaxf(mx[m], 0.f), alpha = first ? 0.f : fast_exp2(-delta);
             mrow[m] = first ? delta : mrow[m] + delta;
             ol[m] = ol[m] * alpha;
 #pragma unroll
@@ -799,19 +787,45 @@
 #pragma unroll
             for (int kb = 0; kb < 4; ++kb) s[m][kb] = s[m][kb] - delta;
         }
-#pragma unroll
-        for (int kb = 0; kb < 4; ++kb)
-#pragma unroll
-            for (int j = 0; j < 4; ++j) s[m][kb][j] = fast_exp2(s[m][kb][j]);
-#pragma unroll
-        for (int kk = 0; kk < 2; ++kk) { const u32x4 pw = pack8(s[m][2 * kk], s[m][2 * kk + 1]); pfr[m][kk] = __builtin_bit_cast(bf16x8, pw); }
-    }
-}
-
-__device__ __forceinline__ void attn_qblock(int b, int h, int q0, float lam, LAS unsigned char* lds, const bf16_t* qbuf, const bf16_t* kbuf, const bf16_t* vT, bf16_t* mix, const float* bias_g, bool var) {
+    }
+#pragma unroll
+    for (int kb = 0; kb < 4; ++kb)
+#pragma unroll
+        for (int j = 0; j < 4; ++j) s[0][kb][j] = fast_exp2(s[0][kb][j]);
+    bf16x8 pf0[2], pf1[2];
+#pragma unroll
+    for (int kk = 0; kk < 2; ++kk) { const u32x4 pw = pack8(s[0][2 * kk], s[0][2 * kk + 1]); pf0[kk] = __builtin_bit_cast(bf16x8, pw); }
+    __builtin_amdgcn_sched_barrier(0);
+#pragma unroll
+    for (int db = 4; db < 8; ++db)
+#pragma unroll
+        for (int kk = 0; kk < 2; ++kk) vf[db * 2 + kk] = *(const LAS bf16x8*)(Vb + (db * 16 + r) * AT_VROW + (((kk * 4 + g) ^ (r >> 1)) * 16));
+    __builtin_amdgcn_sched_barrier(0);
+#pragma unroll
+    for (int i = 0; i < 16; ++i) {
+        const int db = i >> 1, kk = i & 1;
+        o[0][db] = __builtin_amdgcn_mfma_f32_16x16x32_bf16(vf[db * 2 + kk], pf0[kk], o[0][db], 0, 0, 0);
+        s[1][i >> 2][i & 3] = fast_exp2(s[1][i >> 2][i & 3]);
+        __builtin_amdgcn_sched_barrier(0);
+    }
+    const short one = (short)0x3F80; const bf16x8 ones = {one, one, one, one, one, one, one, one};
+    ol[0] = __builtin_amdgcn_mfma_f32_16x16x32_bf16(ones, pf0[0], ol[0], 0, 0, 0);
+    ol[0] = __builtin_amdgcn_mfma_f32_16x16x32_bf16(ones, pf0[1], ol[0], 0, 0, 0);
+#pragma unroll
+    for (int kk = 0; kk < 2; ++kk) { const u32x4 pw = pack8(s[1][2 * kk], s[1][2 * kk + 1]); pf1[kk] = __builtin_bit_cast(bf16x8, pw); }
+    __builtin_amdgcn_sched_barrier(0);
+#pragma unroll
+    for (int kk = 0; kk < 2; ++kk)
+#pragma unroll
+        for (int db = 0; db < 8; ++db) o[1][db] = __builtin_amdgcn_mfma_f32_16x16x32_bf16(vf[db * 2 + kk], pf1[kk], o[1][db], 0, 0, 0);
+    ol[1] = __builtin_amdgcn_mfma_f32_16x16x32_bf16(ones, pf1[0], ol[1], 0, 0, 0);
+    ol[1] = __builtin_amdgcn_mfma_f32_16x16x32_bf16(ones, pf1[1], ol[1], 0, 0, 0);
+    __builtin_amdgcn_sched_barrier(0);
+}
+
+__device__ __forceinline__ void attn_qblock(int b, int h, int q0, float lam, LAS unsigned char* lds, const bf16_t* qbuf, const bf16_t* kbuf, const bf16_t* vT, bf16_t* mix, const float* bias_g, const float* ssm_sq, bool var) {
     int tid = threadIdx.x; asm volatile("" : "+v"(tid));
     const int lane = tid & 63, w = __builtin_amdgcn_readfirstlane(tid >> 6), r = lane & 15, g = lane >> 4;
-    const bool grpB = w >= 4;
     const int qw0 = q0 + w * 16, qrow = qw0 + r;
     LAS float* biasl = (LAS float*)(lds + AT_BIAS);
     __syncthreads();
@@ -829,11 +843,6 @@
         for (int db = 0; db < 8; ++db) o[m][db] = (f32x4){0.f, 0.f, 0.f, 0.f};
     float mrow[2] = {0.f, 0.f};
     f32x4 ol[2] = {(f32x4){0.f, 0.f, 0.f, 0.f}, (f32x4){0.f, 0.f, 0.f, 0.f}};
-    bf16x8 pfr[2][2];
-#pragma unroll
-    for (int m = 0; m < 2; ++m)
-#pragma unroll
-        for (int kk = 0; kk < 2; ++kk) pfr[m][kk] = (bf16x8){0, 0, 0, 0, 0, 0, 0, 0};
     const int ntiles = (q0 + 128) >> 6;
     unsigned gk[2], lk[2], gv[2], lv[2];
 #pragma unroll
@@ -849,25 +858,20 @@
     for (int i = 0; i < 2; ++i) { *(LAS u32x4*)(lds + AT_K0 + lk[i]) = kreg[i]; *(LAS u32x4*)(lds + AT_V0 + lv[i]) = vreg[i]; }
     __syncthreads();
     const float cfar = biasl[128];
-    int cur = 0; bool pend = false;
+    int cur = 0;
     for (int kt = 0; kt < ntiles; ++kt) {
-        const int k0 = kt * 64, nxt = (cur == AT_NBUF - 1) ? 0 : cur + 1, prv = (cur == 0) ? AT_NBUF - 1 : cur - 1;
+        const int k0 = kt * 64, nxt = (cur == AT_NBUF - 1) ? 0 : cur + 1;
         const bool pf = (kt + 1 < ntiles);
         if (pf) {
 #pragma unroll
             for (int i = 0; i < 2; ++i) { kreg[i] = *(const u32x4*)(kbase + (size_t)(k0 + 64) * 512 + gk[i]); vreg[i] = *(const u32x4*)(vbase + (k0 + 64) + gv[i]); } }
-        const bool active = (k0 <= qw0 + 15) && !(ATT_VAR == 7 && var && w >= 4);
-        if (grpB && pend) at_pv(lds + AT_V0 + prv * AT_VBUF, r, g, pfr, o, ol);
-        if (active) at_qk_sm(lds + AT_K0 + cur * AT_KBUF, biasl, r, g, k0, qw0, qrow, cfar, qf, mrow, ol, o, pfr, kt == 0);
-        if (!grpB && active) at_pv(lds + AT_V0 + cur * AT_VBUF, r, g, pfr, o, ol);
-        pend = active;
+        if (k0 <= qw0 + 15) at_tile(lds + AT_K0 + cur * AT_KBUF, lds + AT_V0 + cur * AT_VBUF, biasl, r, g, k0, qw0, qrow, cfar, qf, mrow, ol, o, kt == 0);
         if (pf) {
 #pragma unroll
             for (int i = 0; i < 2; ++i) { *(LAS u32x4*)(lds + AT_K0 + nxt * AT_KBUF + lk[i]) = kreg[i]; *(LAS u32x4*)(lds + AT_V0 + nxt * AT_VBUF + lv[i]) = vreg[i]; } }
         __syncthreads();
         cur = nxt;
     }
-    if (grpB && pend) { const int prv = (cur == 0) ? AT_NBUF - 1 : cur - 1; at_pv(lds + AT_V0 + prv * AT_VBUF, r, g, pfr, o, ol); }
     const float inv0 = 1.f / ol[0][0], inv1 = lam / ol[1][0];
     float ssq = 0.f;
 #pragma unroll
@@ -875,7 +879,7 @@
 #pragma unroll
         for (int j = 0; j < 4; ++j) { const float v = o[0][db][j] * inv0 - o[1][db][j] * inv1; o[0][db][j] = v; ssq += v * v; }
     ssq = fq_sum(ssq);
-    const float rn = rsqrtf(ssq * (1.f / 128.f) + EPS);
+    const float rn = rsqrtf(ssq * (1.f / 128.f) + EPS) * sqrtf(ss_sum16(ssm_sq, b * SEQ + qrow) * (1.f / 512.f) + EPS);
     bf16_t* op = mix + ((size_t)(b * SEQ + qrow)) * D + 512 + h * 128 + g * 4;
 #pragma unroll
     for (int db = 0; db < 8; ++db) *(u32x2*)(op + db * 16) = (u32x2){cvtpk(o[0][db][0] * rn, o[0][db][1] * rn), cvtpk(o[0][db][2] * rn, o[0][db][3] * rn)};
@@ -899,10 +903,10 @@
     (void)ssb; (void)ssm_ss; (void)smalls; (void)hb; (void)ar; (void)wl; (void)hbuf;
     if (threadIdx.x < 2) ((LAS unsigned*)(lds + LDS_XB))[threadIdx.x] = 0u;
     __syncthreads();
-    XcdBarrier xbar = xcd_barrier_post((unsigned*)(KARGS()->ws + WS_CTL) + 1024, (volatile LAS unsigned*)(lds + LDS_XB));
+    (void)xcd_barrier_post((unsigned*)(KARGS()->ws + WS_CTL) + 1024, (volatile LAS unsigned*)(lds + LDS_XB));
     for (int rep = 0; rep < (PROBE == 5 ? 2 : 1); ++rep) prologue(KARGS(), lds, G);
     grid.sync();
-#define GSYNC() xcd_barrier(xbar)
+#define GSYNC() do { XcdBarrier xb_; xb_.bar = (unsigned*)(KARGS()->ws + WS_CTL) + 1024; xb_.x = xb_xcc_id(); xb_.st = (volatile LAS unsigned*)(lds + LDS_XB); xcd_barrier(xb_); } while (0)
 
     for (int l = 0; l < DEPTH; ++l) {
         if (PROBE == 4) { for (int rep = 0; rep < 10; ++rep) GSYNC(); }
@@ -913,7 +917,7 @@
         if (PROBE == 6) { PH StdSched S; S.init(T, D, G, bid, FF, FF); EpiNull E{(float*)(ws + WS_CTL + 20000)};
           gemm_phase<EpiNull, StdSched, false>(lds, (const bf16_t*)(ar + AR_HID), (const bf16_t*)(wl + W_D1), FF, FF, FF, S, E); }
         for (int rep = (PROBE == 7 ? 0 : 1); rep < 2; ++rep)
-        { PH StdSched S; S.init(T, D, G, bid, FF, FF); EpiResid E{hb, ssb + (size_t)(4 * l + 1) * T * 16, (PROBE == 7 && rep == 0) ? 0.f : 0.5f};
+        { PH StdSched S; S.init(T, D, G, bid, FF, FF); EpiResid E{hb, ssb + (size_t)(4 * l + 1) * T * 16, (PROBE == 7 && rep == 0) ? 0.f : 0.5f, nullptr, nullptr};
           gemm_phase<EpiResid, StdSched, true>(lds, (const bf16_t*)(ar + AR_HID), (const bf16_t*)(wl + W_D1), FF, FF, FF, S, E); }
         GSYNC();
         for (int rep = 0; rep < (PROBE == 3 ? 2 : 1); ++rep)
@@ -940,18 +944,13 @@
               int bh = uidx >> 5, j = uidx & 31;
               if (G == 256) { bh = (bid & 7) + 8 * (uidx >> 8); j = bid >> 3; }
               const int b = bh >> 2, h = bh & 3;
-              attn_qblock(b, h, j * 128, lam, lds, (const bf16_t*)(ar + AR_Q), (const bf16_t*)(ar + AR_K), (const bf16_t*)(ar + AR_VT), (bf16_t*)(ar + AR_MIX), smalls + 16, var);
-              attn_qblock(b, h, (63 - j) * 128, lam, lds, (const bf16_t*)(ar + AR_Q), (const bf16_t*)(ar + AR_K), (const bf16_t*)(ar + AR_VT), (bf16_t*)(ar + AR_MIX), smalls + 16, var); }
-          bf16_t* mix = (bf16_t*)(ar + AR_MIX); const float* sq = ssm_ss + (size_t)l * T * 16;
-          for (int row = bid * 8 + wave; row < T; row += G * 8) { const float rs = rsqrtf(ss_sum16(sq, row) * (1.f / 512.f) + EPS);
-              u32x4* p = (u32x4*)(mix + (size_t)row * D) + lane; u32x4 v = *p;
-              v.x = cvtpk(__uint_as_float(v.x << 16) * rs, __uint_as_float(v.x & 0xffff0000u) * rs); v.y = cvtpk(__uint_as_float(v.y << 16) * rs, __uint_as_float(v.y & 0xffff0000u) * rs);
-              v.z = cvtpk(__uint_as_float(v.z << 16) * rs, __uint_as_float(v.z & 0xffff0000u) * rs); v.w = cvtpk(__uint_as_float(v.w << 16) * rs, __uint_as_float(v.w & 0xffff0000u) * rs);
-              *p = v; } }
+              attn_qblock(b, h, j * 128, lam, lds, (const bf16_t*)(ar + AR_Q), (const bf16_t*)(ar + AR_K), (const bf16_t*)(ar + AR_VT), (bf16_t*)(ar + AR_MIX), smalls + 16, ssm_ss + (size_t)l * T * 16, var);
+              attn_qblock(b, h, (63 - j) * 128, lam, lds, (const bf16_t*)(ar + AR_Q), (const bf16_t*)(ar + AR_K), (const bf16_t*)(ar + AR_VT), (bf16_t*)(ar + AR_MIX), smalls + 16, ssm_ss + (size_t)l * T * 16, var); }
+        }
         GSYNC();
         for (int rep = (PROBE == 7 ? 0 : 1); rep < 2; ++rep)
-        { PH StdSched S; S.init(T, D, G, bid, D, D); EpiResid E{hb, ssb + (size_t)(4 * l + 2) * T * 16, (PROBE == 7 && rep == 0) ? 0.f : 1.f};
-          gemm_phase<EpiResid, StdSched, true>(lds, (const bf16_t*)(ar + AR_MIX), (const bf16_t*)(wl + W_OUT), D, D, D, S, E); }
+        { PH StdSched S; S.init(T, D, G, bid, D, D); EpiResidT<true> E{hb, ssb + (size_t)(4 * l + 2) * T * 16, (PROBE == 7 && rep == 0) ? 0.f : 1.f, ssm_ss + (size_t)l * T * 16, (const LAS float*)(lds + LDS_RS)};
+          gemm_phase<EpiResidT<true>, StdSched, true>(lds, (const bf16_t*)(ar + AR_MIX), (const bf16_t*)(wl + W_OUT), D, D, D, S, E); }
         GSYNC();
         for (int rep = 0; rep < (PROBE == 3 ? 2 : 1); ++rep)
         { PH StdSched S; S.init(T, D, G, bid, D, D); EpiWq E{(bf16_t*)(ar + AR_QX), ssb + (size_t)(4 * l + 2) * T * 16, 0.0625f * LOG2E, (const LAS float*)(lds + LDS_RS)};
@@ -966,7 +965,7 @@
           gemm_phase<EpiPV, XaSched, false>(lds, (const bf16_t*)(ar + AR_P), (const bf16_t*)(ws + WS_VXT) + (size_t)l * 1024 * 1024, D, 256, 256, S, E); }
         GSYNC();
         for (int rep = (PROBE == 7 ? 0 : 1); rep < 2; ++rep)
-        { PH StdSched S; S.init(T, D, G, bid, D, D); EpiResid E{hb, ssb + (size_t)(4 * l + 3) * T * 16, (PROBE == 7 && rep == 0) ? 0.f : 1.f};
+        { PH StdSched S; S.init(T, D, G, bid, D, D); EpiResid E{hb, ssb + (size_t)(4 * l + 3) * T * 16, (PROBE == 7 && rep == 0) ? 0.f : 1.f, nullptr, nullptr};
           gemm_phase<EpiResid, StdSched, true>(lds, (const bf16_t*)(ar + AR_OX), (const bf16_t*)(wl + W_O), D, D, D, S, E); }
         GSYNC();
         for (int rep = 0; rep < (PROBE == 2 ? 2 : 1); ++rep)
@@ -976,7 +975,7 @@
         if (PROBE == 6) { PH StdSched S; S.init(T, D, G, bid, FF, FF); EpiNull E{(float*)(ws + WS_CTL + 20000)};
           gemm_phase<EpiNull, StdSched, false>(lds, (const bf16_t*)(ar + AR_HID), (const bf16_t*)(wl + W_D2), FF, FF, FF, S, E); }
         for (int rep = (PROBE == 7 ? 0 : 1); rep < 2; ++rep)
-        { PH StdSched S; S.init(T, D, G, bid, FF, FF); EpiResid E{hb, ssb + (size_t)(4 * l + 4) * T * 16, (PROBE == 7 && rep == 0) ? 0.f : 0.5f};
+        { PH StdSched S; S.init(T, D, G, bid, FF, FF); EpiResid E{hb, ssb + (size_t)(4 * l + 4) * T * 16, (PROBE == 7 && rep == 0) ? 0.f : 0.5f, nullptr, nullptr};
           gemm_phase<EpiResid, StdSched, true>(lds, (const bf16_t*)(ar + AR_HID), (const bf16_t*)(wl + W_D2), FF, FF, FF, S, E); }
         GSYNC();
     }
```
